# Optimization experiments

Measured on AMD Instinct MI355X. Metric: run time of the kernel, lower is better.

The kernel has to match this reference:

```python
"""Hybrid diffusion / flow-matching backbone layer (DEPTH layers) over latent tokens with an un-noised context prefix.

Each layer is ONE adaLN-modulated pre-RMSNorm sub-layer. A single combined input projection feeds two parallel token-mixer branches:
  A) differential attention (8 heads, two softmax maps per head, learned lambda, QK-norm, 2-D axial rotary on latent tokens)
  B) bidirectional HGRN2 gated linear recurrence with state expansion (8 heads, 128x128 state, learned per-layer forget lower bound, chunkwise form)
Each branch is multiplied by its own SiLU gate path, projected to D_MODEL, merged by per-channel sigmoid gates computed from the
normalised input (Griffin-style), then passed through one output projection and added to the residual with the adaLN gate.

Inputs:  x (BATCH, SEQ, D_MODEL), c (BATCH, D_MODEL), ctx (BATCH, CTX_LEN, D_MODEL), c_ctx (D_MODEL,), plus per-layer weights.
Output:  latent stream (BATCH, SEQ, D_MODEL).
"""
import math
import jax
import jax.numpy as jnp
from jax import lax

D_MODEL = 1024
BATCH = 8
SEQ = 4096
DEPTH = 1

CTX_LEN = 256
GRID_W = 64
A_HEADS = 8
A_DH = 64
A_DV = 2 * A_DH
A_WIDTH = A_HEADS * A_DV
H_HEADS = 8
H_DK = 128
H_DV = 128
H_WIDTH = H_HEADS * H_DV
CHUNK = 64
Q_BLOCK = 128
ROPE_BASE = 10000.0
EPS = 1e-6

IN_COLS = (
    ("attn_k", A_HEADS * 2 * A_DH),
    ("attn_v", A_WIDTH),
    ("hgrn_i", H_WIDTH),
    ("hgrn_f_fwd", H_HEADS * H_DK),
    ("hgrn_f_bwd", H_HEADS * H_DK),
    ("attn_q", A_HEADS * 2 * A_DH),
    ("hgrn_q", H_HEADS * H_DK),
    ("attn_z", A_WIDTH),
    ("hgrn_z", H_WIDTH),
    ("merge_gate", 2 * D_MODEL),
)
IN_WIDTH = (4 * A_HEADS * A_DH + A_WIDTH + H_WIDTH + 3 * H_HEADS * H_DK
            + A_WIDTH + H_WIDTH + 2 * D_MODEL)


def _rms(u, gain):
    uf = u.astype(jnp.float32)
    y = uf * lax.rsqrt(jnp.mean(uf * uf, axis=-1, keepdims=True) + EPS)
    return (y * gain.astype(jnp.float32)).astype(u.dtype)


def _cols(w, name):
    start = 0
    for n, width in IN_COLS:
        if n == name:
            return w[:, start:start + width]
        start += width
    raise KeyError(name)


def _axial_rope(n_tok):
    """cos/sin tables (n_tok, A_DH): first half of each head's dims rotate with row, second half with column."""
    rows = n_tok // GRID_W
    row = jnp.repeat(jnp.arange(rows, dtype=jnp.float32), GRID_W)
    col = jnp.tile(jnp.arange(GRID_W, dtype=jnp.float32), rows)
    half = A_DH // 2
    inv = ROPE_BASE ** (-jnp.arange(0, half, 2, dtype=jnp.float32) / half)
    ar = row[:, None] * inv[None, :]
    ac = col[:, None] * inv[None, :]
    ang = jnp.concatenate([ar, ar, ac, ac], axis=-1)
    return jnp.cos(ang), jnp.sin(ang)


def _rotate_half_axial(u):
    ur, uc = jnp.split(u, 2, axis=-1)
    r1, r2 = jnp.split(ur, 2, axis=-1)
    c1, c2 = jnp.split(uc, 2, axis=-1)
    return jnp.concatenate([-r2, r1, -c2, c1], axis=-1)


def _apply_rope(u, cos, sin):
    return (u * cos + _rotate_half_axial(u) * sin).astype(u.dtype)


def _qk_heads(p, gain):
    """(B, T, H*2*dh) -> per-map RMS-normalised (B, H, 2, T, dh)."""
    B, T, _ = p.shape
    u = _rms(p.reshape(B, T, A_HEADS, 2, A_DH), gain)
    return u.transpose(0, 2, 3, 1, 4)


def _v_heads(p):
    B, T, _ = p.shape
    return p.reshape(B, T, A_HEADS, A_DV).transpose(0, 2, 1, 3)


def _diff_attention(q, k, v, lam):
    """q (B,H,2,Tq,dh) pre-scaled, k (B,H,2,S,dh), v (B,H,S,dv) -> (B,Tq,H,dv).
    Output = (softmax(q1 k1^T) - lam * softmax(q2 k2^T)) v, swept over 128-query blocks."""
    B, H, _, T, dh = q.shape
    nb = T // Q_BLOCK
    qb = q.reshape(B, H, 2, nb, Q_BLOCK, dh).transpose(3, 0, 1, 2, 4, 5)

    def block(qblk):
        s = jnp.einsum("bhmqd,bhmkd->bhmqk", qblk, k).astype(jnp.float32)
        p = jax.nn.softmax(s, axis=-1)
        w = p[:, :, 0] - lam * p[:, :, 1]
        return jnp.einsum("bhqk,bhkd->bhqd", w.astype(v.dtype), v)

    o = lax.map(block, qb)
    return o.transpose(1, 0, 3, 2, 4).reshape(B, T, H, A_DV)


def _lower_bound(p, l):
    """Per-channel forget lower bound for layer l: cumulative softmax over DEPTH+1 levels (grows with l, < 1)."""
    return jnp.cumsum(jax.nn.softmax(p.astype(jnp.float32), axis=0), axis=0)[l]


def _log_forget(a, lb):
    B, T, _ = a.shape
    f = lb + (1.0 - lb) * jax.nn.sigmoid(a.astype(jnp.float32))
    return jnp.log(f).reshape(B, T, H_HEADS, H_DK)


def _hgrn2_scan(q, log_f, v, s0):
    """Chunkwise HGRN2: S_t = diag(f_t) S_{t-1} + (1 - f_t) outer v_t, o_t = S_t^T q_t.
    q, log_f: (B,T,H,dk) (q may be None: state only); v: (B,T,H,dv); s0: (B,H,dk,dv) float32."""
    B, T, H, _ = log_f.shape
    n = T // CHUNK

    def chunks(u):
        return u.astype(jnp.float32).reshape(B, n, CHUNK, H, u.shape[-1]).transpose(1, 0, 3, 2, 4)

    k = -jnp.expm1(log_f.astype(jnp.float32))
    xs = (chunks(log_f), chunks(k), chunks(v))
    if q is not None:
        xs = xs + (chunks(q),)
    mask = jnp.tril(jnp.ones((CHUNK, CHUNK), dtype=bool))[:, :, None]

    def step(S, inp):
        g, kk, vv = inp[:3]
        b = jnp.cumsum(g, axis=2)
        b_end = b[:, :, -1:, :]
        S_new = (jnp.exp(b_end[:, :, 0, :])[..., None] * S
                 + jnp.einsum("bhsk,bhsv->bhkv", kk * jnp.exp(b_end - b), vv))
        if q is None:
            return S_new, None
        qq = inp[3]
        decay = jnp.exp(jnp.where(mask, b[:, :, :, None, :] - b[:, :, None, :, :], -jnp.inf))
        scores = jnp.einsum("bhtk,bhtsk,bhsk->bhts", qq, decay, kk)
        o = (jnp.einsum("bhts,bhsv->bhtv", scores, vv)
             + jnp.einsum("bhtk,bhkv->bhtv", qq * jnp.exp(b), S))
        return S_new, o

    S_fin, o = lax.scan(step, s0, xs)
    if q is None:
        return None, S_fin
    return o.transpose(1, 0, 3, 2, 4).reshape(B, T, H, H_DV), S_fin


def _hgrn2_bidir(q_lat, f_lat, b_lat, v_lat, q_ctx, f_ctx, b_ctx, v_ctx):
    """Forward and backward scans with separate forget gates; context scans first (from zero state),
    each latent scan starts from its direction's final context state; directions are summed."""
    B = v_lat.shape[0]
    s0 = jnp.zeros((B, H_HEADS, H_DK, H_DV), jnp.float32)
    flip = lambda u: jnp.flip(u, axis=1)
    o_cf, s_f = _hgrn2_scan(q_ctx, f_ctx, v_ctx, s0)
    o_cb, s_b = _hgrn2_scan(None if q_ctx is None else flip(q_ctx), flip(b_ctx), flip(v_ctx), s0)
    o_lf, _ = _hgrn2_scan(q_lat, f_lat, v_lat, s_f)
    o_lb, _ = _hgrn2_scan(flip(q_lat), flip(b_lat), flip(v_lat), s_b)
    o_ctx = None if q_ctx is None else o_cf + flip(o_cb)
    return o_lf + flip(o_lb), o_ctx


def _merge(h, W, o_attn, o_hgrn, lam_init, subln_g, hgrn_g, w_ba, w_bh, w_o):
    """Per-head norms, SiLU gate paths, per-branch projections, sigmoid-gated merge, output projection."""
    B, T, _ = h.shape
    ya = (_rms(o_attn, subln_g) * (1.0 - lam_init)).reshape(B, T, A_WIDTH) * jax.nn.silu(h @ _cols(W, "attn_z"))
    yh = _rms(o_hgrn.astype(h.dtype), hgrn_g).reshape(B, T, H_WIDTH) * jax.nn.silu(h @ _cols(W, "hgrn_z"))
    g_a, g_h = jnp.split(jax.nn.sigmoid(h @ _cols(W, "merge_gate")), 2, axis=-1)
    return (g_a * (ya @ w_ba) + g_h * (yh @ w_bh)) @ w_o


def setup_inputs(seed: int = 0) -> dict:
    key = jax.random.key(seed)
    ks = jax.random.split(key, 24)
    D = D_MODEL

    def nrm(k, shape, s):
        return jax.random.normal(k, shape, jnp.float32) * s

    return {
        "x": nrm(ks[0], (BATCH, SEQ, D), 1.0),
        "c": nrm(ks[1], (BATCH, D), 1.0),
        "ctx": nrm(ks[2], (BATCH, CTX_LEN, D), 1.0),
        "c_ctx": nrm(ks[3], (D,), 1.0),
        "w_mod": nrm(ks[4], (DEPTH, D, 3 * D), D ** -0.5),
        "b_mod": nrm(ks[5], (DEPTH, 3 * D), 0.02),
        "norm_gain": 1.0 + nrm(ks[6], (DEPTH, D), 0.02),
        "w_in": nrm(ks[7], (DEPTH, D, IN_WIDTH), D ** -0.5),
        "q_norm_gain": 1.0 + nrm(ks[8], (DEPTH, A_DH), 0.02),
        "k_norm_gain": 1.0 + nrm(ks[9], (DEPTH, A_DH), 0.02),
        "lambda_q1": nrm(ks[10], (DEPTH, A_DH), 0.1),
        "lambda_k1": nrm(ks[11], (DEPTH, A_DH), 0.1),
        "lambda_q2": nrm(ks[12], (DEPTH, A_DH), 0.1),
        "lambda_k2": nrm(ks[13], (DEPTH, A_DH), 0.1),
        "subln_gain": 1.0 + nrm(ks[14], (DEPTH, A_DV), 0.02),
        "hgrn_lb_fwd": nrm(ks[15], (DEPTH + 1, H_HEADS * H_DK), 0.5),
        "hgrn_lb_bwd": nrm(ks[16], (DEPTH + 1, H_HEADS * H_DK), 0.5),
        "hgrn_norm_gain": 1.0 + nrm(ks[17], (DEPTH, H_DV), 0.02),
        "w_br_attn": nrm(ks[18], (DEPTH, A_WIDTH, D), A_WIDTH ** -0.5),
        "w_br_hgrn": nrm(ks[19], (DEPTH, H_WIDTH, D), H_WIDTH ** -0.5),
        "w_out": nrm(ks[20], (DEPTH, D, D), D ** -0.5),
    }


def reference(x, c, ctx, c_ctx, w_mod, b_mod, norm_gain, w_in, q_norm_gain, k_norm_gain,
              lambda_q1, lambda_k1, lambda_q2, lambda_k2, subln_gain, hgrn_lb_fwd, hgrn_lb_bwd,
              hgrn_norm_gain, w_br_attn, w_br_hgrn, w_out):
    B, T, _ = x.shape
    Lc = ctx.shape[1]
    cos, sin = _axial_rope(T)
    q_scale = A_DH ** -0.5
    f32 = jnp.float32
    for l in range(DEPTH):
        last = l == DEPTH - 1
        W = w_in[l]
        lam_init = 0.8 - 0.6 * math.exp(-0.3 * l)
        mod = jax.nn.silu(c) @ w_mod[l] + b_mod[l]
        shift, scale, gate = jnp.split(mod[:, None, :], 3, axis=-1)
        mod_c = jax.nn.silu(c_ctx) @ w_mod[l] + b_mod[l]
        shift_c, scale_c, gate_c = jnp.split(mod_c, 3, axis=-1)
        h = _rms(x, norm_gain[l]) * (1.0 + scale) + shift
        hc = _rms(ctx, norm_gain[l]) * (1.0 + scale_c) + shift_c

        lam = (jnp.exp(jnp.sum(lambda_q1[l].astype(f32) * lambda_k1[l].astype(f32)))
               - jnp.exp(jnp.sum(lambda_q2[l].astype(f32) * lambda_k2[l].astype(f32))) + lam_init)
        k_c = _qk_heads(hc @ _cols(W, "attn_k"), k_norm_gain[l])
        v_c = _v_heads(hc @ _cols(W, "attn_v"))
        q_l = _apply_rope(_qk_heads(h @ _cols(W, "attn_q"), q_norm_gain[l]), cos, sin) * q_scale
        k_l = _apply_rope(_qk_heads(h @ _cols(W, "attn_k"), k_norm_gain[l]), cos, sin)
        v_l = _v_heads(h @ _cols(W, "attn_v"))
        o_a = _diff_attention(q_l, jnp.concatenate([k_c, k_l], axis=3),
                              jnp.concatenate([v_c, v_l], axis=2), lam)

        lb_f = _lower_bound(hgrn_lb_fwd, l)
        lb_b = _lower_bound(hgrn_lb_bwd, l)
        q_h = jax.nn.silu(h @ _cols(W, "hgrn_q")).reshape(B, T, H_HEADS, H_DK)
        f_l = _log_forget(h @ _cols(W, "hgrn_f_fwd"), lb_f)
        b_l = _log_forget(h @ _cols(W, "hgrn_f_bwd"), lb_b)
        v_hl = (h @ _cols(W, "hgrn_i")).reshape(B, T, H_HEADS, H_DV)
        f_c = _log_forget(hc @ _cols(W, "hgrn_f_fwd"), lb_f)
        b_c = _log_forget(hc @ _cols(W, "hgrn_f_bwd"), lb_b)
        v_hc = (hc @ _cols(W, "hgrn_i")).reshape(B, Lc, H_HEADS, H_DV)
        q_hc = None if last else jax.nn.silu(hc @ _cols(W, "hgrn_q")).reshape(B, Lc, H_HEADS, H_DK)
        o_h, o_hc = _hgrn2_bidir(q_h, f_l, b_l, v_hl, q_hc, f_c, b_c, v_hc)

        y = _merge(h, W, o_a, o_h, lam_init, subln_gain[l], hgrn_norm_gain[l],
                   w_br_attn[l], w_br_hgrn[l], w_out[l])
        if not last:
            q_c = _qk_heads(hc @ _cols(W, "attn_q"), q_norm_gain[l]) * q_scale
            o_ac = _diff_attention(q_c, k_c, v_c, lam)
            ctx = ctx + gate_c * _merge(hc, W, o_ac, o_hc, lam_init, subln_gain[l], hgrn_norm_gain[l],
                                        w_br_attn[l], w_br_hgrn[l], w_out[l])
        x = x + gate * y
    return x
```

## Files before the change

### kernel.hip

```cpp
#include <hip/hip_runtime.h>
#include <cstdio>
#include <cstdint>

#ifndef MK_ONE_LAUNCH
#define MK_ONE_LAUNCH 1
#endif

constexpr int NB = 8, T = 4096, D = 1024, LC = 256, S = LC + T, M = NB * T, MC = NB * LC, MALL = NB * S;
constexpr int NH = 8;
constexpr int NIN = 11264;
constexpr float EPS = 1e-6f;
constexpr float LAM_INIT = 0.2f;
constexpr float LOG2E = 1.4426950408889634f;

#define GAS __attribute__((address_space(1)))
#define LAS __attribute__((address_space(3)))
typedef unsigned short bf16_t;
typedef short bf16x8 __attribute__((ext_vector_type(8)));
typedef short s16x4 __attribute__((ext_vector_type(4)));
typedef float f32x4 __attribute__((ext_vector_type(4)));
typedef float f32x2 __attribute__((ext_vector_type(2)));
typedef float f32x16 __attribute__((ext_vector_type(16)));
typedef unsigned u32x4 __attribute__((ext_vector_type(4)));
typedef unsigned u32x2 __attribute__((ext_vector_type(2)));
typedef GAS unsigned gu32;

constexpr size_t MiB = 1u << 20;
constexpr size_t WS_CTL = 0, CTL_ZERO_BYTES = 1 * MiB;
constexpr size_t WS_PAR = 1 * MiB;
constexpr size_t WS_WIN = 2 * MiB;
constexpr size_t WS_WBA = 24 * MiB, WS_WBH = 26 * MiB, WS_WO = 28 * MiB;
constexpr size_t WS_HC = 30 * MiB;
constexpr size_t WS_KALL = 34 * MiB, WS_VALL = 102 * MiB, WS_IALL = 170 * MiB, WS_GF = 238 * MiB, WS_GB = 306 * MiB;
constexpr size_t WS_Q = 374 * MiB, WS_QH = 438 * MiB;
constexpr size_t WS_END = 502 * MiB;
constexpr size_t WS_YA = 34 * MiB, WS_YHH = 98 * MiB, WS_GA = 162 * MiB, WS_GH = 438 * MiB, WS_MM = 290 * MiB;
constexpr size_t OUT_H = 0, OUT_YH = 64 * MiB, OUT_GA = 64 * MiB;
constexpr int PAR_MOD = 0;
constexpr int PAR_LBF = 9 * 3072, PAR_LBB = PAR_LBF + 1024;
constexpr int PAR_ROPE = PAR_LBB + 1024;
constexpr int PAR_SCAL = PAR_ROPE + 2048;
constexpr int CW_BAR = 4096;

constexpr int RING_BYTES = 131072;
constexpr int LDSCTL_OFF = RING_BYTES, MISC_OFF = LDSCTL_OFF + 320;
constexpr int LDS_BYTES = 147456;
constexpr int XS_OFF = 136 * 1024;

#define LDS_WAIT() asm volatile("s_waitcnt lgkmcnt(0)" ::: "memory")
#define VM_WAIT() asm volatile("s_waitcnt vmcnt(0)" ::: "memory")
__device__ __forceinline__ unsigned f2bf(float f) { unsigned u = __builtin_bit_cast(unsigned, f); return (u + 0x7fffu + ((u >> 16) & 1u)) >> 16; }
__device__ __forceinline__ unsigned pk2(float lo, float hi) { return f2bf(lo) | (f2bf(hi) << 16); }
__device__ __forceinline__ float bf2f(unsigned short b) { return __builtin_bit_cast(float, (unsigned)b << 16); }
__device__ __forceinline__ float bflo(unsigned w) { return __builtin_bit_cast(float, w << 16); }
__device__ __forceinline__ float bfhi(unsigned w) { return __builtin_bit_cast(float, w & 0xffff0000u); }
__device__ __forceinline__ unsigned cvt_pk_bf16(float lo, float hi) { unsigned r; asm volatile("v_cvt_pk_bf16_f32 %0, %1, %2" : "=v"(r) : "v"(lo), "v"(hi)); return r; }
__device__ __forceinline__ unsigned pk_f16(float lo, float hi) { _Float16 a = (_Float16)lo, b = (_Float16)hi; return (unsigned)__builtin_bit_cast(unsigned short, a) | ((unsigned)__builtin_bit_cast(unsigned short, b) << 16); }
__device__ __forceinline__ float f16lo(unsigned w) { return (float)__builtin_bit_cast(_Float16, (unsigned short)(w & 0xffffu)); }
__device__ __forceinline__ float f16hi(unsigned w) { return (float)__builtin_bit_cast(_Float16, (unsigned short)(w >> 16)); }
__device__ __forceinline__ float sigmoidf_(float v) { return __builtin_amdgcn_rcpf(1.f + __builtin_amdgcn_exp2f(-v * LOG2E)); }
__device__ __forceinline__ float siluf_(float v) { return v * sigmoidf_(v); }
__device__ __forceinline__ float wave_sum(float v) {
#pragma unroll
    for (int o = 1; o < 64; o <<= 1) v += __shfl_xor(v, o);
    return v;
}

namespace pg8 {
constexpr int BM = 256, BK = 64, HALF = 128, HTB = HALF * BK * 2, STAGE_BYTES = 8 * HTB, NXCD = 8, WGM = 2;
__host__ __device__ __forceinline__ int lds_byte(int r, int c) { const int st = (r >> 4) * 2 + (c >> 5), rr = r & 15, cc = c & 31, ob = rr * 64 + cc * 2; return st * 1024 + (ob ^ (((ob >> 9) & 1) << 5)); }
__host__ __device__ __forceinline__ void stage_rc(int b, int& R, int& C) { const int st = b / 1024, sb = b % 1024, swz = sb ^ (((sb >> 9) & 1) << 5); R = (st >> 1) * 16 + swz / 64; C = (st & 1) * 32 + (swz % 64) / 2; }
__host__ __device__ __forceinline__ int perm32(int rho) { const int n = rho >> 4, i = rho & 15; return 8 * (i >> 2) + 4 * n + (i & 3); }

struct Unit { int pm, pn, kind; const char* A; const char* B; };

__device__ __forceinline__ void tile_map(int wgid_in, int nM, int nN, int& pm, int& pn) {
    const int nwg = nM * nN; int wgid = wgid_in;
    { const int q = nwg / NXCD, r = nwg % NXCD, xcd = wgid % NXCD, off = wgid / NXCD; wgid = (xcd < r ? xcd * (q + 1) : r * (q + 1) + (xcd - r) * q) + off; }
    const int nig = WGM * nN, gid = wgid / nig, fm = gid * WGM, gsz = (nM - fm) < WGM ? (nM - fm) : WGM;
    pm = fm + ((wgid % nig) % gsz); pn = (wgid % nig) / gsz;
}

template <class Epi, class Sched, bool ALIGN_EPI, bool SP2>
__device__ __forceinline__ void gemm_phase(LAS unsigned char* lds, const int K, const Sched& S, const Epi& E) {
    int tid_ = threadIdx.x; asm volatile("" : "+v"(tid_));
    const int tid = tid_, wid = __builtin_amdgcn_readfirstlane(tid >> 6), lane = tid & 63, wr = wid >> 2, wc = wid & 3, fr = lane & 15, fq = lane >> 4;
    const int nt = K / BK;
    unsigned voffA[2], voffB[2];
#pragma unroll
    for (int i = 0; i < 2; ++i) { int R, C; stage_rc(tid * 16 + i * 8192, R, C); const int Rb = Epi::PERM ? ((R & ~31) + perm32(R & 31)) : R;
        voffA[i] = (unsigned)(R * K + C) * 2u; voffB[i] = (unsigned)(Rb * K + C) * 2u; }
    const size_t kstep = (size_t)(BK * 2);
    const size_t hstep = (size_t)HALF * K * 2;
    const unsigned ldsw = (unsigned)wid * 1024u;
    const int aoff = lds_byte(wr * 64 + fr, fq * 8), boff = lds_byte(wc * 32 + fr, fq * 8);
#define PG8_SA(b, h) (((b) * 2 + (h)) * HTB)
#define PG8_SB(b, h) ((4 + (b) * 2 + (h)) * HTB)
#define PG8_STAGE(bufoff, gbase, voff) do { _Pragma("unroll") for (int _i = 0; _i < 2; ++_i) \
        __builtin_amdgcn_global_load_lds((const unsigned*)((const char*)(gbase) + (voff)[_i]), (LAS unsigned*)(lds + (bufoff) + ldsw + _i * 8192), 16, 0, 0); } while (0)
#define PG8_LDA(dst, b, h) do { _Pragma("unroll") for (int m = 0; m < 4; ++m) _Pragma("unroll") for (int k = 0; k < 2; ++k) dst[m][k] = *(const LAS bf16x8*)(lds + PG8_SA(b, h) + aoff + m * 2048 + k * 1024); } while (0)
#define PG8_LDB(dst, b, h) do { _Pragma("unroll") for (int n = 0; n < 2; ++n) _Pragma("unroll") for (int k = 0; k < 2; ++k) dst[n][k] = *(const LAS bf16x8*)(lds + PG8_SB(b, h) + boff + n * 2048 + k * 1024); } while (0)
#define PG8_MMA(ai, bj, At, Bt) do { __builtin_amdgcn_s_setprio(1); _Pragma("unroll") for (int m = 0; m < 4; ++m) _Pragma("unroll") for (int n = 0; n < 2; ++n) _Pragma("unroll") for (int k = 0; k < 2; ++k) \
        acc[ai][bj][m][n] = __builtin_amdgcn_mfma_f32_16x16x32_bf16(Bt[n][k], At[m][k], acc[ai][bj][m][n], 0, 0, 0); __builtin_amdgcn_s_setprio(0); } while (0)
#define PG8_WAIT_V(n) asm volatile("s_waitcnt vmcnt(" #n ")" ::: "memory")
#define PG8_WAIT_L(n) asm volatile("s_waitcnt lgkmcnt(" #n ")" ::: "memory")
#define PG8_BAR __builtin_amdgcn_s_barrier()
#define PG8_SCHED __builtin_amdgcn_sched_barrier(0)
    Unit cur, nxt; int ui = 0;
    if (!S.next(0, cur)) return;
    f32x4 acc[2][2][4][2];
#pragma unroll
    for (int a = 0; a < 2; ++a)
#pragma unroll
        for (int b = 0; b < 2; ++b)
#pragma unroll
            for (int m = 0; m < 4; ++m)
#pragma unroll
                for (int n = 0; n < 2; ++n) acc[a][b][m][n] = (f32x4){0.f, 0.f, 0.f, 0.f};
    bf16x8 At[4][2], B0[2][2], B1[2][2];
    const char* cA = cur.A; const char* cB = cur.B;
    if constexpr (SP2) {
        PG8_STAGE(PG8_SB(0, 0), cB, voffB); PG8_STAGE(PG8_SB(0, 1), cB + hstep, voffB); PG8_STAGE(PG8_SA(0, 0), cA, voffA); PG8_STAGE(PG8_SA(0, 1), cA + hstep, voffA);
        if (wr == 1) PG8_BAR;
        PG8_WAIT_V(2); PG8_BAR;
        PG8_STAGE(PG8_SB(1, 0), cB + kstep, voffB); PG8_STAGE(PG8_SA(1, 0), cA + kstep, voffA); PG8_STAGE(PG8_SB(1, 1), cB + hstep + kstep, voffB);
        PG8_WAIT_V(6); PG8_BAR;
    } else {
        PG8_STAGE(PG8_SB(0, 0), cB, voffB); PG8_STAGE(PG8_SA(0, 0), cA, voffA); PG8_STAGE(PG8_SB(0, 1), cB + hstep, voffB); PG8_STAGE(PG8_SA(0, 1), cA + hstep, voffA);
        if (wr == 1) PG8_BAR;
        PG8_WAIT_V(4); PG8_BAR;
        PG8_STAGE(PG8_SB(1, 0), cB + kstep, voffB); PG8_STAGE(PG8_SA(1, 0), cA + kstep, voffA); PG8_STAGE(PG8_SB(1, 1), cB + hstep + kstep, voffB);
        PG8_WAIT_V(6); PG8_BAR;
    }
    for (;;) {
        const bool has_next = S.next(ui + 1, nxt);
        const char* nA = has_next ? nxt.A : cA; const char* nB = has_next ? nxt.B : cB;
        for (int t = 0; t < nt; t += 2) {
            if constexpr (Epi::MID) { if (t == nt / 2) E.mid(acc, cur, wr, wc, fr, fq); }
            const bool last = (t == nt - 2);
            const char* a1 = cA + (size_t)(t + 1) * kstep;
            const char* a2 = last ? nA : cA + (size_t)(t + 2) * kstep; const char* b2 = last ? nB : cB + (size_t)(t + 2) * kstep;
            const char* a3 = a2 + kstep; const char* b3 = b2 + kstep;
            if constexpr (SP2) {
            PG8_LDB(B0, 0, 0); PG8_LDB(B1, 0, 1); PG8_SCHED; PG8_LDA(At, 0, 0); PG8_STAGE(PG8_SA(1, 1), a1 + hstep, voffA);
            PG8_WAIT_V(8); PG8_WAIT_L(0); PG8_BAR; PG8_MMA(0, 0, At, B0); PG8_MMA(0, 1, At, B1); PG8_BAR; PG8_SCHED;
            PG8_LDA(At, 0, 1); PG8_STAGE(PG8_SB(0, 0), b2, voffB); PG8_STAGE(PG8_SB(0, 1), b2 + hstep, voffB); PG8_STAGE(PG8_SA(0, 0), a2, voffA);
            PG8_WAIT_V(8); PG8_WAIT_L(0); PG8_BAR; PG8_MMA(1, 0, At, B0); PG8_MMA(1, 1, At, B1); PG8_BAR; PG8_SCHED;
            PG8_LDB(B0, 1, 0); PG8_LDB(B1, 1, 1); PG8_SCHED; PG8_LDA(At, 1, 0); PG8_STAGE(PG8_SA(0, 1), a2 + hstep, voffA);
            PG8_WAIT_V(8); PG8_WAIT_L(0); PG8_BAR; PG8_MMA(0, 0, At, B0); PG8_MMA(0, 1, At, B1); PG8_BAR; PG8_SCHED;
            PG8_LDA(At, 1, 1); PG8_STAGE(PG8_SB(1, 0), b3, voffB); PG8_STAGE(PG8_SB(1, 1), b3 + hstep, voffB); PG8_STAGE(PG8_SA(1, 0), a3, voffA);
            PG8_WAIT_V(8); PG8_WAIT_L(0); PG8_BAR; PG8_MMA(1, 0, At, B0); PG8_MMA(1, 1, At, B1); PG8_BAR; PG8_SCHED;
            } else {
            PG8_LDB(B0, 0, 0); PG8_SCHED; PG8_LDA(At, 0, 0); PG8_STAGE(PG8_SA(1, 1), a1 + hstep, voffA);
            PG8_WAIT_L(8); PG8_BAR; PG8_WAIT_L(0); PG8_MMA(0, 0, At, B0); PG8_BAR; PG8_SCHED;
            PG8_LDB(B1, 0, 1); PG8_STAGE(PG8_SB(0, 0), b2, voffB);
            PG8_BAR; PG8_WAIT_L(0); PG8_MMA(0, 1, At, B1); PG8_BAR;
            PG8_LDA(At, 0, 1); PG8_STAGE(PG8_SA(0, 0), a2, voffA);
            PG8_BAR; PG8_WAIT_L(0); PG8_MMA(1, 0, At, B0); PG8_BAR; PG8_SCHED;
            PG8_STAGE(PG8_SB(0, 1), b2 + hstep, voffB);
            PG8_WAIT_V(6); PG8_BAR; PG8_MMA(1, 1, At, B1); PG8_BAR;
            PG8_LDB(B0, 1, 0); PG8_SCHED; PG8_LDA(At, 1, 0); PG8_STAGE(PG8_SA(0, 1), a2 + hstep, voffA);
            PG8_WAIT_L(8); PG8_BAR; PG8_WAIT_L(0); PG8_MMA(0, 0, At, B0); PG8_BAR; PG8_SCHED;
            PG8_LDB(B1, 1, 1); PG8_STAGE(PG8_SB(1, 0), b3, voffB);
            PG8_BAR; PG8_WAIT_L(0); PG8_MMA(0, 1, At, B1); PG8_BAR;
            PG8_LDA(At, 1, 1); PG8_STAGE(PG8_SA(1, 0), a3, voffA);
            PG8_BAR; PG8_WAIT_L(0); PG8_MMA(1, 0, At, B0); PG8_BAR; PG8_SCHED;
            PG8_STAGE(PG8_SB(1, 1), b3 + hstep, voffB);
            PG8_WAIT_V(6); PG8_BAR; PG8_MMA(1, 1, At, B1); PG8_BAR;
            }
        }
        if constexpr (ALIGN_EPI) { if (wr == 0) PG8_BAR; }
        E(acc, cur, wr, wc, fr, fq);
        if (!has_next) break;
#pragma unroll
        for (int a = 0; a < 2; ++a)
#pragma unroll
            for (int b = 0; b < 2; ++b)
#pragma unroll
                for (int m = 0; m < 4; ++m)
#pragma unroll
                    for (int n = 0; n < 2; ++n) acc[a][b][m][n] = (f32x4){0.f, 0.f, 0.f, 0.f};
        cur = nxt; cA = nA; cB = nB; ++ui;
        if constexpr (ALIGN_EPI) { if (wr == 1) PG8_BAR; }
    }
    PG8_WAIT_V(0);
    if constexpr (!ALIGN_EPI) { if (wr == 0) PG8_BAR; }
    PG8_BAR;
#undef PG8_SA
#undef PG8_SB
#undef PG8_STAGE
#undef PG8_LDA
#undef PG8_LDB
#undef PG8_MMA
#undef PG8_WAIT_V
#undef PG8_WAIT_L
#undef PG8_BAR
#undef PG8_SCHED
}
}

#define XB_TMO      128
#define XB_XCNT(j)  (256  + 64 * (j))
#define XB_XSUB(j)  (1280 + 64 * (j))
#define XB_XGEN(j)  (2304 + 64 * (j))
#define XB_TOP      3328
#define XB_TOPGEN   3392
#define XCD_BAR_WORDS 3456
#define XB_SPIN_CAP (1u << 20)
__device__ __forceinline__ unsigned xb_ld(unsigned* p)              { return __hip_atomic_load(p, __ATOMIC_RELAXED, __HIP_MEMORY_SCOPE_AGENT); }
__device__ __forceinline__ unsigned xb_add(unsigned* p, unsigned v) { return __hip_atomic_fetch_add(p, v, __ATOMIC_RELAXED, __HIP_MEMORY_SCOPE_AGENT); }
__device__ __forceinline__ unsigned xb_xcc_id() { return (unsigned)__builtin_amdgcn_s_getreg((3 << 11) | 20) & 0xFu; }
#define XB_SPIN(cond, bar) do { unsigned _sp = 0; while (cond) { __builtin_amdgcn_s_sleep(1); \
    if ((++_sp & 255u) == 0u) { if (xb_ld(&(bar)[XB_TMO])) break; if (_sp > XB_SPIN_CAP) { atomicAdd(&(bar)[XB_TMO], 1u); break; } } } } while (0)
struct XcdBarrier { unsigned* bar; unsigned x; volatile LAS unsigned* st; };
__device__ __forceinline__ XcdBarrier xcd_barrier_post(unsigned* bar, volatile LAS unsigned* st) {
    XcdBarrier b; b.bar = bar; b.x = xb_xcc_id(); b.st = st;
    if (threadIdx.x == 0) (void)xb_add(&bar[XB_XCNT(b.x)], 1u);
    return b;
}
__device__ __forceinline__ void xcd_barrier_complete(unsigned* bar, unsigned x, unsigned& nloc, unsigned& nx) {
    const unsigned G = gridDim.x * gridDim.y * gridDim.z;
    unsigned sum, cnt, mine, sp = 0u;
    for (;;) {
        sum = 0u; cnt = 0u; mine = 0u;
#pragma unroll
        for (unsigned j = 0; j < 16; ++j) { const unsigned c = xb_ld(&bar[XB_XCNT(j)]); sum += c; cnt += (c > 0u) ? 1u : 0u; mine = (j == x) ? c : mine; }
        if (sum == G) break;
        __builtin_amdgcn_s_sleep(1);
        if ((++sp & 255u) == 0u) { if (xb_ld(&bar[XB_TMO])) break; if (sp > XB_SPIN_CAP) { atomicAdd(&bar[XB_TMO], 1u); break; } }
    }
    nloc = mine > 0u ? mine : 1u; nx = cnt > 0u ? cnt : 1u;
}
__device__ __forceinline__ void xcd_barrier(const XcdBarrier& b) {
    asm volatile("s_waitcnt vmcnt(0)" ::: "memory");
    __syncthreads();
    if (threadIdx.x == 0) {
        unsigned* bar = b.bar;
        __builtin_amdgcn_s_waitcnt(0);
        unsigned nloc = b.st[0], nx = b.st[1];
        if (nloc == 0u) { xcd_barrier_complete(bar, b.x, nloc, nx); b.st[0] = nloc; b.st[1] = nx; }
        const unsigned old = xb_add(&bar[XB_XSUB(b.x)], 1u);
        const unsigned gen = old / nloc;
        if (old + 1u == (gen + 1u) * nloc) {
            __builtin_amdgcn_fence(__ATOMIC_RELEASE, "agent");
            asm volatile("s_waitcnt vmcnt(0)" ::: "memory");
            const unsigned og = xb_add(&bar[XB_TOP], 1u);
            const unsigned tg = og / nx;
            if (og + 1u == (tg + 1u) * nx) xb_add(&bar[XB_TOPGEN], 1u);
            else XB_SPIN(xb_ld(&bar[XB_TOPGEN]) == tg, bar);
            __builtin_amdgcn_fence(__ATOMIC_ACQUIRE, "agent");
            xb_add(&bar[XB_XGEN(b.x)], 1u);
            asm volatile("s_waitcnt vmcnt(0)" ::: "memory");
        } else {
            XB_SPIN(xb_ld(&bar[XB_XGEN(b.x)]) == gen, bar);
            __builtin_amdgcn_fence(__ATOMIC_ACQUIRE, "agent");
            asm volatile("s_waitcnt vmcnt(0)" ::: "memory");
        }
    }
    __syncthreads();
}

struct Args { const float* in[21]; float* out; unsigned char* ws; int ph_lo, ph_hi; };
struct Frame {
    LAS unsigned char* lds; unsigned char* ldsg;
    int tid, lane, wave, vcu, G;
    const float* in[21]; unsigned char* ws; unsigned char* outb; float* par;
};
enum { IN_X = 0, IN_C, IN_CTX, IN_CCTX, IN_WMOD, IN_BMOD, IN_NG, IN_WIN, IN_QG, IN_KG, IN_LQ1, IN_LK1, IN_LQ2, IN_LK2, IN_SUBG, IN_LBF, IN_LBB, IN_HG, IN_WBA, IN_WBH, IN_WO };

__device__ __forceinline__ int qk_slot(int l) { return 128 * ((l >> 5) & 1) + 32 * (l >> 6) + 8 * ((l >> 2) & 3) + 4 * ((l >> 4) & 1) + (l & 3); }
template <bool QKPERM>
__device__ __forceinline__ void p0_transpose_item(const float* W, int K, int N, bf16_t* WT, LAS float* scr, int item, int lane, const int opitch) {
    const int nblk = N / 32, kb = item / nblk, nb = item % nblk, k0 = 64 * kb, n0 = 32 * nb;
    float wv[32];
#pragma unroll
    for (int i = 0; i < 32; ++i) wv[i] = W[(size_t)(k0 + 2 * i + (lane >> 5)) * N + n0 + (lane & 31)];
#pragma unroll
    for (int i = 0; i < 32; ++i) scr[(2 * i + (lane >> 5)) * 33 + (lane & 31)] = wv[i];
    LDS_WAIT(); asm volatile("" ::: "memory");
    const int c = lane & 7;
#pragma unroll
    for (int j = 0; j < 4; ++j) { const int n = (lane >> 3) + 8 * j; const LAS float* s = scr + (8 * c) * 33 + n;
        u32x4 o; o.x = pk2(s[0 * 33], s[1 * 33]); o.y = pk2(s[2 * 33], s[3 * 33]); o.z = pk2(s[4 * 33], s[5 * 33]); o.w = pk2(s[6 * 33], s[7 * 33]);
        int nd = n0 + n; if constexpr (QKPERM) { if (nd < 1024 || (nd >= 5120 && nd < 6144)) nd = (nd & ~255) + qk_slot(nd & 255); }
        *(GAS u32x4*)(WT + (size_t)nd * opitch + k0 + 8 * c) = o; }
    LDS_WAIT(); asm volatile("" ::: "memory");
}
__device__ __forceinline__ void p0_weights(Frame& F) {
    {
        LAS float* scr = (LAS float*)(F.lds + F.wave * 16384);
        const int gw = F.vcu * 8 + F.wave, NGW = F.G * 8;
        constexpr int I_IN = (D / 64) * (NIN / 32), I_SQ = (D / 64) * (D / 32);
        constexpr int NITEMS = I_IN + 3 * I_SQ;
        for (int it = gw; it < NITEMS; it += NGW) {
            int r = it;
            if (r < I_IN) { p0_transpose_item<true>(F.in[IN_WIN], D, NIN, (bf16_t*)(F.ws + WS_WIN), scr, r, F.lane, D); continue; } r -= I_IN;
            if (r < I_SQ) { p0_transpose_item<false>(F.in[IN_WBA], D, D, (bf16_t*)(F.ws + WS_WBA), scr, r, F.lane, 2 * D); continue; } r -= I_SQ;
            if (r < I_SQ) { p0_transpose_item<false>(F.in[IN_WBH], D, D, (bf16_t*)(F.ws + WS_WBA) + D, scr, r, F.lane, 2 * D); continue; } r -= I_SQ;
            p0_transpose_item<false>(F.in[IN_WO], D, D, (bf16_t*)(F.ws + WS_WO), scr, r, F.lane, D);
        }
    }
}
__device__ __forceinline__ void p0a(Frame& F) {
    const int j = (int)blockIdx.x;
    if (j < 96) {
        LAS float* sc = (LAS float*)F.lds;
        LAS float* red = (LAS float*)(F.lds + 40960);
        { float cv[18];
#pragma unroll
          for (int q = 0; q < 18; ++q) { const int i = F.tid + 512 * q, k = i & 1023; cv[q] = (q < 16) ? F.in[IN_C][(q >> 1) * 1024 + k] : F.in[IN_CCTX][k]; }
#pragma unroll
          for (int q = 0; q < 18; ++q) sc[F.tid + 512 * q] = cv[q] / (1.f + __expf(-cv[q])); }
        __syncthreads();
        const int col = F.tid & 31, ks = F.tid >> 5, n = 32 * j + col;
        float acc[9];
#pragma unroll
        for (int r = 0; r < 9; ++r) acc[r] = 0.f;
        const float* wm = F.in[IN_WMOD];
        for (int kb = 0; kb < 64; kb += 16) {
            float w[16];
#pragma unroll
            for (int u = 0; u < 16; ++u) w[u] = wm[(size_t)(ks * 64 + kb + u) * 3072 + n];
#pragma unroll
            for (int u = 0; u < 16; ++u) { const int k = ks * 64 + kb + u;
#pragma unroll
                for (int r = 0; r < 9; ++r) acc[r] += sc[r * 1024 + k] * w[u]; } }
#pragma unroll
        for (int r = 0; r < 9; ++r) red[(ks * 9 + r) * 32 + col] = acc[r];
        __syncthreads();
        if (F.tid < 288) { const int r = F.tid >> 5, c2 = F.tid & 31; float s = 0.f;
#pragma unroll
            for (int q = 0; q < 16; ++q) s += red[(q * 9 + r) * 32 + c2];
            F.par[PAR_MOD + r * 3072 + 32 * j + c2] = s + F.in[IN_BMOD][32 * j + c2]; }
        __syncthreads();
    } else if (j == 96) {
        for (int i = F.tid; i < 1024; i += 512) {
            { const float p0 = F.in[IN_LBF][i], p1 = F.in[IN_LBF][1024 + i]; F.par[PAR_LBF + i] = 1.f / (1.f + expf(p1 - p0)); }
            { const float p0 = F.in[IN_LBB][i], p1 = F.in[IN_LBB][1024 + i]; F.par[PAR_LBB + i] = 1.f / (1.f + expf(p1 - p0)); }
            { const int pos = i >> 4, fi = i & 15; const double inv = exp(-(double)(2 * fi) / 32.0 * log(10000.0)); const double ang = (double)pos * inv;
              F.par[PAR_ROPE + 2 * i] = (float)cos(ang); F.par[PAR_ROPE + 2 * i + 1] = (float)sin(ang); }
        }
        if (F.tid < 64) {
            const int l = F.tid;
            const float d1 = wave_sum(F.in[IN_LQ1][l] * F.in[IN_LK1][l]), d2 = wave_sum(F.in[IN_LQ2][l] * F.in[IN_LK2][l]);
            float mq = fabsf(F.in[IN_QG][l]), mk = fabsf(F.in[IN_KG][l]);
#pragma unroll
            for (int o = 1; o < 64; o <<= 1) { mq = fmaxf(mq, __shfl_xor(mq, o)); mk = fmaxf(mk, __shfl_xor(mk, o)); }
            if (l == 0) { F.par[PAR_SCAL] = expf(d1) - expf(d2) + LAM_INIT; F.par[PAR_SCAL + 1] = 8.f * mq * mk * LOG2E * 1.01f; }
        }
    }
}
__device__ __forceinline__ void p0b(Frame& F) {
    const int gw = F.vcu * 8 + F.wave, NGW = F.G * 8;
    const GAS f32x4* gn = (const GAS f32x4*)F.in[IN_NG] + F.lane;
    for (int m0 = gw; m0 < M + MC; m0 += 2 * NGW) {
        f32x4 v[2][4]; float rstd[2]; const int mm[2] = {m0, m0 + NGW};
#pragma unroll
        for (int q = 0; q < 2; ++q) { const int m = mm[q] < M + MC ? mm[q] : m0; const float* xrow = (m < M) ? F.in[IN_X] + (size_t)m * D : F.in[IN_CTX] + (size_t)(m - M) * D;
            const GAS f32x4* xr = (const GAS f32x4*)xrow + F.lane;
#pragma unroll
            for (int j = 0; j < 4; ++j) v[q][j] = xr[64 * j]; }
#pragma unroll
        for (int q = 0; q < 2; ++q) { float s = 0.f;
#pragma unroll
            for (int j = 0; j < 4; ++j) s += (v[q][j].x * v[q][j].x + v[q][j].y * v[q][j].y) + (v[q][j].z * v[q][j].z + v[q][j].w * v[q][j].w);
            rstd[q] = 1.f / sqrtf(wave_sum(s) * (1.f / D) + EPS); }
#pragma unroll
        for (int q = 0; q < 2; ++q) { const int m = mm[q]; if (m >= M + MC) break;
            const bool lat = m < M; const int mr = lat ? (m >> 12) : 8;
            bf16_t* orow = lat ? (bf16_t*)(F.outb + OUT_H) + (size_t)m * D : (bf16_t*)(F.ws + WS_HC) + (size_t)(m - M) * D;
            const GAS f32x4* sh = (const GAS f32x4*)(F.par + PAR_MOD + mr * 3072) + F.lane;
            const GAS f32x4* scl = (const GAS f32x4*)(F.par + PAR_MOD + mr * 3072 + 1024) + F.lane;
            GAS u32x2* o8 = (GAS u32x2*)orow + F.lane;
#pragma unroll
            for (int j = 0; j < 4; ++j) { const f32x4 g = gn[64 * j], a = scl[64 * j], b = sh[64 * j];
                const f32x4 h = v[q][j] * rstd[q] * g * (a + 1.f) + b;
                u32x2 w; w.x = pk2(h.x, h.y); w.y = pk2(h.z, h.w); o8[64 * j] = w; } }
    }
}

struct SchedIn {
    int G, c; const char* H; const char* HC; const char* W;
    __device__ __forceinline__ bool next(int i, pg8::Unit& u) const {
        const int L = i * G + c; constexpr int NLAT = 128 * 28, NCTX = 8 * 20;
        if (L >= NLAT + NCTX) return false;
        if (L < NLAT) { pg8::tile_map(L, 128, 28, u.pm, u.pn); u.kind = 0; u.A = H + (size_t)u.pm * (256 * 1024 * 2); }
        else { const int r = L - NLAT; u.pm = r & 7; u.pn = r >> 3; u.kind = 1; u.A = HC + (size_t)u.pm * (256 * 1024 * 2); }
        u.B = W + (size_t)u.pn * (256 * 1024 * 2); return true;
    }
};
template <int MODE> struct EpiProbe {
    static constexpr bool PERM = true, MID = false;
    unsigned char* scratch;
    __device__ __forceinline__ void operator()(const f32x4 (&acc)[2][2][4][2], const pg8::Unit& u, int wr, int wc, int fr, int fq) const {
        if constexpr (MODE == 3) {
#pragma unroll
            for (int ai = 0; ai < 2; ++ai)
#pragma unroll
                for (int bj = 0; bj < 2; ++bj)
#pragma unroll
                    for (int m = 0; m < 4; ++m) asm volatile("" :: "v"(acc[ai][bj][m][0]), "v"(acc[ai][bj][m][1]));
            return; }
        bf16_t* base = (bf16_t*)scratch; const int row0 = (u.pm & 127) * 256 + wr * 64 + fr, cg0 = (u.pn & 3) * 256 + wc * 32 + 8 * fq;
#pragma unroll
        for (int ai = 0; ai < 2; ++ai)
#pragma unroll
            for (int m = 0; m < 4; ++m) { bf16_t* rowp = base + (size_t)(row0 + ai * 128 + m * 16) * 1024 + cg0;
#pragma unroll
                for (int bj = 0; bj < 2; ++bj) { const f32x4 v0 = acc[ai][bj][m][0], v1 = acc[ai][bj][m][1]; u32x4 w;
                    w.x = cvt_pk_bf16(v0[0], v0[1]); w.y = cvt_pk_bf16(v0[2], v0[3]); w.z = cvt_pk_bf16(v1[0], v1[1]); w.w = cvt_pk_bf16(v1[2], v1[3]);
                    *(u32x4*)(rowp + bj * 128) = w; } }
    }
};
struct EpiIn {
    static constexpr bool PERM = true, MID = false;
    unsigned char* ws; const float* par; const float* kgain; const float* qgain;
    __device__ __forceinline__ void qk_epi(const f32x4 (&acc)[2][2][4][2], const pg8::Unit& u, int wr, int wc, int fr, int fq, const bool isq) const {
        const int head = (u.pn & 3) * 2 + (wc >> 1), map = wc & 1;
        const float gs = isq ? 0.125f * LOG2E : 1.f; const float* gp = (isq ? qgain : kgain) + 4 * fq;
        const bool rope = (u.kind == 0);
        unsigned char* ub; int rs;
        if (isq) { ub = ws + WS_Q + ((size_t)(u.pm * 256 + wr * 64) * 1024 + head * 128 + map * 64) * 2; rs = 1024; }
        else { const int bb = rope ? (u.pm >> 4) : u.pm, s0 = rope ? LC + (u.pm & 15) * 256 : 0; ub = ws + WS_KALL + (((size_t)(bb * NH + head) * S + s0 + wr * 64) * 128 + map * 64) * 2; rs = 128; }
        const unsigned loff = (unsigned)(fr * rs + 4 * fq) * 2u;
#pragma unroll
        for (int ai = 0; ai < 2; ++ai)
#pragma unroll
            for (int m = 0; m < 4; ++m) {
                const int lr = ai * 128 + wr * 64 + m * 16 + fr;
                float ss = 0.f;
#pragma unroll
                for (int bj = 0; bj < 2; ++bj)
#pragma unroll
                    for (int n = 0; n < 2; ++n) { const f32x4 x = acc[ai][bj][m][n]; ss += (x[0] * x[0] + x[1] * x[1]) + (x[2] * x[2] + x[3] * x[3]); }
                ss += __shfl_xor(ss, 16); ss += __shfl_xor(ss, 32);
                const float rstd = gs / sqrtf(ss * (1.f / 64.f) + EPS);
                const int tpos = (u.pm & 15) * 256 + lr;
                unsigned char* rowp = ub + (size_t)((ai * 128 + m * 16) * rs * 2) + loff;
#pragma unroll
                for (int bj = 0; bj < 2; ++bj) {
                    f32x4 a = acc[ai][bj][m][0] * rstd * *(const f32x4*)(gp + 32 * bj), bq = acc[ai][bj][m][1] * rstd * *(const f32x4*)(gp + 32 * bj + 16);
                    if (rope) { const int pos = bj ? (tpos & 63) : (tpos >> 6);
                        const f32x4 c0 = *(const f32x4*)(par + PAR_ROPE + pos * 32 + 8 * fq), c1 = *(const f32x4*)(par + PAR_ROPE + pos * 32 + 8 * fq + 4);
                        const f32x4 cs = (f32x4){c0[0], c0[2], c1[0], c1[2]}, sn = (f32x4){c0[1], c0[3], c1[1], c1[3]};
                        const f32x4 a2 = a * cs - bq * sn; bq = bq * cs + a * sn; a = a2; }
                    u32x2 w0, w1; w0.x = cvt_pk_bf16(a[0], a[1]); w0.y = cvt_pk_bf16(a[2], a[3]); w1.x = cvt_pk_bf16(bq[0], bq[1]); w1.y = cvt_pk_bf16(bq[2], bq[3]);
                    *(u32x2*)(rowp + 64 * bj) = w0; *(u32x2*)(rowp + 64 * bj + 32) = w1; }
            }
    }
    __device__ __forceinline__ void operator()(const f32x4 (&acc)[2][2][4][2], const pg8::Unit& u, int wr, int wc, int fr, int fq) const {
        const int grp = u.pn >> 2, cg0 = (u.pn & 3) * 256 + wc * 32 + 8 * fq;
        if (grp == 0 || grp == 5) { qk_epi(acc, u, wr, wc, fr, fq, grp == 5); return; }
        unsigned char* ub; size_t hstride;
        { const int hd0 = (u.pn & 3) * 2;
          if (grp < 5) { const int bb = (u.kind == 0) ? (u.pm >> 4) : u.pm, s0 = (u.kind == 0) ? LC + (u.pm & 15) * 256 : 0;
              ub = ws + WS_KALL + (size_t)grp * (68 * MiB) + (((size_t)(bb * NH + hd0) * S + s0 + wr * 64) * 128 + wc * 32) * 2; hstride = (size_t)S * 256; }
          else { ub = ws + WS_QH + (((size_t)((u.pm >> 4) * NH + hd0) * T + (u.pm & 15) * 256 + wr * 64) * 128 + wc * 32) * 2; hstride = (size_t)T * 256; } }
        const unsigned loff = (unsigned)(fr * 128 + 8 * fq) * 2u;
        f32x4 lb[2][2];
        if (grp == 3 || grp == 4) {
            const float* lbp = par + (grp == 3 ? PAR_LBF : PAR_LBB) + cg0;
#pragma unroll
            for (int bj = 0; bj < 2; ++bj)
#pragma unroll
                for (int n = 0; n < 2; ++n) lb[bj][n] = *(const f32x4*)(lbp + bj * 128 + 4 * n);
        }
#pragma unroll
        for (int ai = 0; ai < 2; ++ai)
#pragma unroll
            for (int m = 0; m < 4; ++m) { unsigned char* rowp = ub + (size_t)((ai * 128 + m * 16) * 256) + loff;
#pragma unroll
                for (int bj = 0; bj < 2; ++bj) { f32x4 v0 = acc[ai][bj][m][0], v1 = acc[ai][bj][m][1]; u32x4 w;
                    if (grp == 3 || grp == 4) {
#pragma unroll
                        for (int e = 0; e < 4; ++e) { v0[e] = __logf(lb[bj][0][e] + (1.f - lb[bj][0][e]) * sigmoidf_(v0[e])); v1[e] = __logf(lb[bj][1][e] + (1.f - lb[bj][1][e]) * sigmoidf_(v1[e])); }
                        w.x = pk_f16(v0[0], v0[1]); w.y = pk_f16(v0[2], v0[3]); w.z = pk_f16(v1[0], v1[1]); w.w = pk_f16(v1[2], v1[3]);
                    } else {
                        if (grp == 6) {
#pragma unroll
                            for (int e = 0; e < 4; ++e) { v0[e] = siluf_(v0[e]); v1[e] = siluf_(v1[e]); }
                        }
                        w.x = cvt_pk_bf16(v0[0], v0[1]); w.y = cvt_pk_bf16(v0[2], v0[3]); w.z = cvt_pk_bf16(v1[0], v1[1]); w.w = cvt_pk_bf16(v1[2], v1[3]);
                    }
                    *(u32x4*)(rowp + bj * hstride) = w; } }
    }
};

namespace attn {
constexpr int LDK = 128, KVBLK = 64;
constexpr int SHM_V = KVBLK * 128 * 2, SHM_K = KVBLK * 128 * 2;
#define KSWZ(row, colB) ((row) * 256 + ((colB) ^ (((row) & 15) << 4)))
#define SBAR() __builtin_amdgcn_sched_barrier(0)
__device__ __forceinline__ int crow(int r, int hi) { return (r & 3) + 8 * (r >> 2) + 4 * hi; }
__device__ __forceinline__ void expA_(f32x16& p0) {
#pragma unroll
    for (int r = 0; r < 16; ++r) p0[r] = __builtin_amdgcn_exp2f(p0[r]);
}
template <bool NOEXP>
__device__ __forceinline__ void finishSM_(f32x16& p0, f32x16& p1, float& l_reg, bf16x8& pa0, bf16x8& pa1, bf16x8& pa2, bf16x8& pa3) {
    if constexpr (!NOEXP) {
#pragma unroll
    for (int r = 0; r < 16; ++r) p1[r] = __builtin_amdgcn_exp2f(p1[r]); }
    float ps = 0;
#pragma unroll
    for (int r = 0; r < 16; ++r) ps += p0[r];
#pragma unroll
    for (int r = 0; r < 16; ++r) ps += p1[r];
    l_reg += ps;
#define PK4(P, BASE, OUT) do { unsigned a0 = cvt_pk_bf16(P[BASE + 0], P[BASE + 1]), a1 = cvt_pk_bf16(P[BASE + 2], P[BASE + 3]);   \
    unsigned b0 = cvt_pk_bf16(P[BASE + 4], P[BASE + 5]), b1 = cvt_pk_bf16(P[BASE + 6], P[BASE + 7]);                              \
    auto r0 = __builtin_amdgcn_permlane32_swap(a0, b0, false, false); auto r1 = __builtin_amdgcn_permlane32_swap(a1, b1, false, false); \
    u32x4 w = {r0[0], r1[0], r0[1], r1[1]}; OUT = *reinterpret_cast<bf16x8*>(&w); } while (0)
    PK4(p0, 0, pa0); PK4(p0, 8, pa1); PK4(p1, 0, pa2); PK4(p1, 8, pa3);
#undef PK4
}
__device__ __forceinline__ void qkt_(f32x16& p0, f32x16& p1, const char* Ks, const bf16x8* qr, int r32, int hi, int mapcol) {
    p0 = f32x16{}; p1 = f32x16{};
#pragma unroll
    for (int d0 = 0; d0 < 4; ++d0) { const int cb = mapcol + (d0 * 16 + hi * 8) * 2;
        const bf16x8 b0 = *reinterpret_cast<const bf16x8*>(Ks + KSWZ(r32, cb));
        const bf16x8 b1 = *reinterpret_cast<const bf16x8*>(Ks + KSWZ(32 + r32, cb));
        p0 = __builtin_amdgcn_mfma_f32_32x32x16_bf16(b0, qr[d0], p0, 0, 0, 0); p1 = __builtin_amdgcn_mfma_f32_32x32x16_bf16(b1, qr[d0], p1, 0, 0, 0); }
}
__device__ __forceinline__ int v_st(int k, int c) { const int kk = (k & ~0xC) | ((k & 4) << 1) | ((k & 8) >> 1); return ((kk >> 3) * 4 + (c >> 5)) * 512 + ((kk & 7) * 32 + (c & 31)) * 2; }
__device__ __forceinline__ int v_rd_base(int lane) { return ((lane & 3) << 3) | (((lane >> 2) & 3) << 6) | (((lane >> 4) & 1) << 5) | (((lane >> 5) & 1) << 8); }
constexpr int v_rd_off(int d0, int ks, int half) { return d0 * 512 + ks * 4096 + half * 2048; }
typedef short v4i16_t __attribute__((ext_vector_type(4)));
template <int OFF> __device__ __forceinline__ s16x4 tr_read(int vb) {
    return __builtin_bit_cast(s16x4, __builtin_amdgcn_ds_read_tr16_b64_v4i16((LAS v4i16_t*)(unsigned)(vb + OFF)));
}
struct VFrag { s16x4 l0, h0, l1, h1, l2, h2, l3, h3; };
template <int D0> __device__ __forceinline__ void v_reads(VFrag& f, int vb) {
    f.l0 = tr_read<v_rd_off(D0, 0, 0)>(vb); f.h0 = tr_read<v_rd_off(D0, 0, 1)>(vb); f.l1 = tr_read<v_rd_off(D0, 1, 0)>(vb); f.h1 = tr_read<v_rd_off(D0, 1, 1)>(vb);
    f.l2 = tr_read<v_rd_off(D0, 2, 0)>(vb); f.h2 = tr_read<v_rd_off(D0, 2, 1)>(vb); f.l3 = tr_read<v_rd_off(D0, 3, 0)>(vb); f.h3 = tr_read<v_rd_off(D0, 3, 1)>(vb);
}
__device__ __forceinline__ void pv_mma(f32x16& od, const VFrag& f, bf16x8 pa0, bf16x8 pa1, bf16x8 pa2, bf16x8 pa3) {
#define PK(L, H) (bf16x8){L[0], L[1], L[2], L[3], H[0], H[1], H[2], H[3]}
    od = __builtin_amdgcn_mfma_f32_32x32x16_bf16(pa0, PK(f.l0, f.h0), od, 0, 0, 0);
    od = __builtin_amdgcn_mfma_f32_32x32x16_bf16(pa1, PK(f.l1, f.h1), od, 0, 0, 0);
    od = __builtin_amdgcn_mfma_f32_32x32x16_bf16(pa2, PK(f.l2, f.h2), od, 0, 0, 0);
    od = __builtin_amdgcn_mfma_f32_32x32x16_bf16(pa3, PK(f.l3, f.h3), od, 0, 0, 0);
#undef PK
}
__device__ __forceinline__ void pv_d0_(f32x16* o, int vb, bf16x8 pa0, bf16x8 pa1, bf16x8 pa2, bf16x8 pa3) {
    VFrag fa, fb;
    v_reads<0>(fa, vb); v_reads<1>(fb, vb);
    __builtin_amdgcn_sched_group_barrier(0x100, 16, 0);
    pv_mma(o[0], fa, pa0, pa1, pa2, pa3);
    v_reads<2>(fa, vb); pv_mma(o[1], fb, pa0, pa1, pa2, pa3);
    v_reads<3>(fb, vb); pv_mma(o[2], fa, pa0, pa1, pa2, pa3);
    pv_mma(o[3], fb, pa0, pa1, pa2, pa3);
}
__device__ __forceinline__ void glds16(const void* gsrc, unsigned lds_dst) { unsigned keep;
    asm volatile("s_mov_b32 %0, m0\n\ts_mov_b32 m0, %2\n\ts_nop 0\n\tglobal_load_lds_dwordx4 %1, off\n\ts_mov_b32 m0, %0" : "=&s"(keep) : "v"(gsrc), "s"(lds_dst) : "memory"); }
template <int ABL>
__device__ __forceinline__ void attn_unit(const bf16_t* Qb, bf16_t* Ob, const bf16_t* __restrict__ Kh, const bf16_t* __restrict__ Vh, const float lam, const float shift2, const float* __restrict__ subg, char* lds, LAS unsigned char* ldsl) {
#define qkt(P0, P1, ...) do { if constexpr (ABL & 4) { P0 = f32x16{}; P1 = f32x16{}; asm volatile("" : "+v"(P0), "+v"(P1)); } else { attn::qkt_(P0, P1, __VA_ARGS__); } } while (0)
#define expA(P0) do { if constexpr (!(ABL & 2)) attn::expA_(P0); } while (0)
#define finishSM(...) attn::finishSM_<(ABL & 2) != 0>(__VA_ARGS__)
#define pv_d0(o, vb, a0, a1, a2, a3) do { if constexpr (ABL & 1) { asm volatile("" :: "v"(a0), "v"(a1), "v"(a2), "v"(a3)); } else { attn::pv_d0_(o, vb, a0, a1, a2, a3); } } while (0)
    int tid_ = threadIdx.x; asm volatile("" : "+v"(tid_));
    const int tid = tid_, wid = __builtin_amdgcn_readfirstlane(tid >> 6), lane = tid & 63, r32 = lane & 31, hi = lane >> 5, map = wid >> 2, wq = wid & 3;
    float l_reg = 0; f32x16 o[4] = {}; bf16x8 qr[4];
    const bf16_t* Qw = Qb + (size_t)(wq * 32 + r32) * 1024 + map * 64 + hi * 8;
#pragma unroll
    for (int d0 = 0; d0 < 4; ++d0) qr[d0] = *reinterpret_cast<const bf16x8*>(Qw + d0 * 16);
    const int mapcol = map * 128;
    const int vb0 = (int)(uintptr_t)lds + v_rd_base(lane);
    constexpr int SLOT = SHM_V + SHM_K;
    unsigned ksrc[2], vsrc[2];
#pragma unroll
    for (int i = 0; i < 2; ++i) {
        { const int row = 8 * wid + 4 * i + (lane >> 4), c = (lane & 15) ^ (row & 15); ksrc[i] = (unsigned)(row * 256 + c * 16); }
        { const int sub = 4 * wid + 2 * i + (lane >> 5), kk = (sub >> 2) * 8 + ((lane >> 2) & 7), key = (kk & ~0xC) | ((kk & 4) << 1) | ((kk & 8) >> 1), c = (sub & 3) * 32 + (lane & 3) * 8;
          vsrc[i] = (unsigned)(key * 256 + c * 2); }
    }
    const unsigned ldsw = (unsigned)wid * 2048u, lds0 = (unsigned)(uintptr_t)lds;
#define DMA(t) do { if constexpr (ABL & 8) break; const char* vt_ = (const char*)Vh + (size_t)(t) * (KVBLK * LDK * 2); const char* kt_ = (const char*)Kh + (size_t)(t) * (KVBLK * LDK * 2); const unsigned so_ = (unsigned)((t) & 3) * SLOT + ldsw; \
    _Pragma("unroll") for (int i_ = 0; i_ < 2; ++i_) { \
        glds16(vt_ + vsrc[i_], (unsigned)__builtin_amdgcn_readfirstlane((int)(lds0 + so_ + i_ * 1024))); \
        glds16(kt_ + ksrc[i_], (unsigned)__builtin_amdgcn_readfirstlane((int)(lds0 + so_ + SHM_V + i_ * 1024))); } } while (0)
#define WAITBAR(N) asm volatile("s_waitcnt vmcnt(" #N ") lgkmcnt(0)\n\ts_barrier" ::: "memory")
    f32x16 pA0, pA1, pB0, pB1; bf16x8 pa0, pa1, pa2, pa3; constexpr int NT = S / KVBLK;
#define SL(t) (((t) & 3) * SLOT)
    DMA(0); DMA(1); WAITBAR(4);
    if (map == 0) {
        DMA(2); qkt(pA0, pA1, lds + SHM_V, qr, r32, hi, mapcol); expA(pA0);
#pragma unroll 1
        for (int j = 1; j + 1 < NT; j += 2) {
            WAITBAR(4); if (j + 2 < NT) DMA(j + 2);
            qkt(pB0, pB1, lds + SL(j) + SHM_V, qr, r32, hi, mapcol);
            finishSM(pA0, pA1, l_reg, pa0, pa1, pa2, pa3);
            pv_d0(o, vb0 + SL(j - 1), pa0, pa1, pa2, pa3); expA(pB0);
            if (j + 3 < NT) { WAITBAR(4); DMA(j + 3); } else { WAITBAR(0); }
            qkt(pA0, pA1, lds + SL(j + 1) + SHM_V, qr, r32, hi, mapcol);
            finishSM(pB0, pB1, l_reg, pa0, pa1, pa2, pa3);
            pv_d0(o, vb0 + SL(j), pa0, pa1, pa2, pa3); expA(pA0);
        }
        WAITBAR(0);
        qkt(pB0, pB1, lds + SL(NT - 1) + SHM_V, qr, r32, hi, mapcol);
        finishSM(pA0, pA1, l_reg, pa0, pa1, pa2, pa3);
        pv_d0(o, vb0 + SL(NT - 2), pa0, pa1, pa2, pa3); expA(pB0);
        finishSM(pB0, pB1, l_reg, pa0, pa1, pa2, pa3);
        pv_d0(o, vb0 + SL(NT - 1), pa0, pa1, pa2, pa3);
    } else {
        DMA(2); qkt(pA0, pA1, lds + SHM_V, qr, r32, hi, mapcol); expA(pA0); finishSM(pA0, pA1, l_reg, pa0, pa1, pa2, pa3);
#pragma unroll 1
        for (int j = 1; j < NT; ++j) {
            if (j + 2 < NT) { WAITBAR(4); DMA(j + 2); } else { WAITBAR(0); }
            pv_d0(o, vb0 + SL(j - 1), pa0, pa1, pa2, pa3);
            qkt(pA0, pA1, lds + SL(j) + SHM_V, qr, r32, hi, mapcol); expA(pA0);
            finishSM(pA0, pA1, l_reg, pa0, pa1, pa2, pa3);
        }
        pv_d0(o, vb0 + SL(NT - 1), pa0, pa1, pa2, pa3);
    }
#undef SL
#undef DMA
#undef WAITBAR
    { auto rr = __builtin_amdgcn_permlane32_swap(__float_as_uint(l_reg), __float_as_uint(l_reg), false, false); l_reg = __uint_as_float(rr[0]) + __uint_as_float(rr[1]); }
    const int lane_e = (int)__builtin_amdgcn_mbcnt_hi(~0u, __builtin_amdgcn_mbcnt_lo(~0u, 0u)), r32e = lane_e & 31, hie = lane_e >> 5;
    float* wsf = (float*)(lds + XS_OFF) + wid * 64;
    if (hie == 0) wsf[r32e] = l_reg;
    asm volatile("s_waitcnt lgkmcnt(0)" ::: "memory");
    float rli[16];
#pragma unroll
    for (int r = 0; r < 16; ++r) rli[r] = __builtin_amdgcn_rcpf(wsf[crow(r, hie)]);
    __syncthreads();
    float* exch = (float*)lds + (size_t)wq * 4096 + lane_e;
    if (map == 1) {
#pragma unroll
        for (int r = 0; r < 16; ++r) { const float sc2 = lam * rli[r];
#pragma unroll
            for (int d0 = 0; d0 < 4; ++d0) exch[(r * 4 + d0) * 64] = o[d0][r] * sc2; }
    }
    __syncthreads();
    if (map == 0) {
        float sg[4];
#pragma unroll
        for (int d0 = 0; d0 < 4; ++d0) sg[d0] = subg[32 * d0 + r32e] * (1.f - LAM_INIT);
#pragma unroll
        for (int r = 0; r < 16; ++r) {
            float v[4]; float ss = 0.f;
#pragma unroll
            for (int d0 = 0; d0 < 4; ++d0) { v[d0] = o[d0][r] * rli[r] - exch[(r * 4 + d0) * 64]; ss += v[d0] * v[d0]; }
            ss += __shfl_xor(ss, 1); ss += __shfl_xor(ss, 2); ss += __shfl_xor(ss, 4); ss += __shfl_xor(ss, 8); ss += __shfl_xor(ss, 16);
            const float rstd = 1.f / sqrtf(ss * (1.f / 128.f) + EPS);
            bf16_t* srow = (bf16_t*)(lds + 65536 + wq * 8704 + crow(r, hie) * 272) + r32e;
#pragma unroll
            for (int d0 = 0; d0 < 4; ++d0) srow[32 * d0] = (bf16_t)f2bf(v[d0] * rstd * sg[d0]);
        }
        asm volatile("s_waitcnt lgkmcnt(0)" ::: "memory");
#pragma unroll
        for (int i = 0; i < 8; ++i) { const int row = 4 * i + (lane_e >> 4), ch = lane_e & 15;
            const u32x4 val = *(const u32x4*)(lds + 65536 + wq * 8704 + row * 272 + ch * 16);
            *(u32x4*)(Ob + (size_t)(wq * 32 + row) * 1024 + ch * 8) = val; }
    }
    __syncthreads();
#undef qkt
#undef expA
#undef finishSM
#undef pv_d0
}
#undef KSWZ
#undef SBAR
}

namespace hg {
typedef short v4i16_t __attribute__((ext_vector_type(4)));
constexpr int PITCH = 288, APITCH = 160;
constexpr int OFF_QT = 0, OFF_KT = 64 * PITCH, OFF_VV = 2 * 64 * PITCH, OFF_ASC = 3 * 64 * PITCH, OFF_OB = OFF_ASC + 64 * APITCH, OFF_TOT = OFF_OB + 64 * PITCH, OFF_C1 = OFF_TOT + 4096, OFF_C2 = OFF_C1 + 512, OFF_D = OFF_C2 + 512, OFF_VV2 = OFF_D + 512, OFF_QST = OFF_VV2 + 64 * PITCH, OFF_END = OFF_QST + 512 * 32;
static_assert(OFF_END <= RING_BYTES, "hgrn LDS");
__device__ __forceinline__ bf16x8 trpair(const LAS unsigned char* p) {
    const s16x4 lo = __builtin_bit_cast(s16x4, __builtin_amdgcn_ds_read_tr16_b64_v4i16((LAS v4i16_t*)p));
    const s16x4 hi = __builtin_bit_cast(s16x4, __builtin_amdgcn_ds_read_tr16_b64_v4i16((LAS v4i16_t*)(p + 8 * PITCH)));
    return (bf16x8){lo[0], lo[1], lo[2], lo[3], hi[0], hi[1], hi[2], hi[3]};
}
__device__ __forceinline__ int prow(int t) { return (t & ~12) | ((t & 4) << 1) | ((t & 8) >> 1); }
constexpr int QPITCH = 272;
struct HgRegs { u32x4 ga, gb, qa, qb, va, vb; };
struct HgG { u32x4 ga, gb; };
#define HG_ROW(p) ((dir == 0) ? (p) : ((p) < LC ? (LC - 1 - (p)) : (S + LC - 1 - (p))))
template <int ABL>
__device__ __forceinline__ void hg_prefetch(HgRegs& R, const int c, const int dir, const int t0, const int oc, const unsigned short* G, const unsigned short* I, const unsigned short* QH) {
    if constexpr (ABL & 4) return;
    const int r0 = HG_ROW(c * 64 + t0), r1 = HG_ROW(c * 64 + t0 + 1);
    R.ga = __builtin_nontemporal_load((const u32x4*)(G + (size_t)r0 * 128 + 8 * oc)); R.gb = __builtin_nontemporal_load((const u32x4*)(G + (size_t)r1 * 128 + 8 * oc));
    R.va = __builtin_nontemporal_load((const u32x4*)(I + (size_t)r0 * 128 + 8 * oc)); R.vb = __builtin_nontemporal_load((const u32x4*)(I + (size_t)r1 * 128 + 8 * oc));
    { const int q0 = c >= LC / 64 ? r0 - LC : 0, q1 = c >= LC / 64 ? r1 - LC : 0;
      R.qa = __builtin_nontemporal_load((const u32x4*)(QH + (size_t)q0 * 128 + 8 * oc)); R.qb = __builtin_nontemporal_load((const u32x4*)(QH + (size_t)q1 * 128 + 8 * oc)); }
}
#define HG_BAR() asm volatile("s_waitcnt lgkmcnt(0)\n\ts_barrier" ::: "memory")
__device__ __forceinline__ void hg_prefix(const HgG& R, float (&inc)[8], float (&ex)[8], const int lg) {
#pragma unroll
    for (int ep = 0; ep < 4; ++ep) {
#pragma unroll
        for (int hh = 0; hh < 2; ++hh) { const int e = 2 * ep + hh;
            const float s = (hh ? f16hi(R.ga[ep]) : f16lo(R.ga[ep])) + (hh ? f16hi(R.gb[ep]) : f16lo(R.gb[ep]));
            const float p1 = __builtin_bit_cast(float, __builtin_amdgcn_mov_dpp(__builtin_bit_cast(int, s), 0x90, 0xf, 0xf, false));
            const float s2 = (lg >= 1) ? s + p1 : s;
            const float p2 = __builtin_bit_cast(float, __builtin_amdgcn_mov_dpp(__builtin_bit_cast(int, s2), 0x44, 0xf, 0xf, false));
            inc[e] = (lg >= 2) ? s2 + p2 : s2; ex[e] = inc[e] - s; } }
}
__device__ __forceinline__ void hg_e1(const HgG& R, LAS unsigned char* lds, const int w, const int oc, const int lg) {
    float inc[8], ex[8]; hg_prefix(R, inc, ex, lg);
    if (lg == 3) { *(LAS f32x4*)(lds + OFF_TOT + (w * 128 + 8 * oc) * 4) = (f32x4){inc[0], inc[1], inc[2], inc[3]}; *(LAS f32x4*)(lds + OFF_TOT + (w * 128 + 8 * oc + 4) * 4) = (f32x4){inc[4], inc[5], inc[6], inc[7]}; }
}
__device__ __forceinline__ void hg_e2(const HgG& R, LAS unsigned char* lds, const int tid, const int w, const int oc, const int lg, const int t0) {
    float inc[8], ex[8]; hg_prefix(R, inc, ex, lg);
    const u32x4 qa = *(const LAS u32x4*)(lds + OFF_QST + tid * 32), qb = *(const LAS u32x4*)(lds + OFF_QST + tid * 32 + 16);
    u32x4 oq0, oq1, ok0, ok1;
#pragma unroll
    for (int ep = 0; ep < 4; ++ep) {
        float cum0 = 0.f, cum1 = 0.f, off0 = 0.f, off1 = 0.f, bm0 = 0.f, bm1 = 0.f;
#pragma unroll
        for (int k = 0; k < 8; ++k) { const f32x2 t = *(const LAS f32x2*)(lds + OFF_TOT + (k * 128 + 8 * oc + 2 * ep) * 4);
            if (k == w) { off0 = cum0; off1 = cum1; } cum0 += t.x; cum1 += t.y; if (k == 3) { bm0 = cum0; bm1 = cum1; } }
        const float xa0 = f16lo(R.ga[ep]), xa1 = f16hi(R.ga[ep]), xb0 = f16lo(R.gb[ep]), xb1 = f16hi(R.gb[ep]);
        const float ba0 = off0 + ex[2 * ep] + xa0, ba1 = off1 + ex[2 * ep + 1] + xa1, bb0 = ba0 + xb0, bb1 = ba1 + xb1;
        const float eaa0 = __builtin_amdgcn_exp2f(fminf(ba0 - bm0, 80.f) * LOG2E), eaa1 = __builtin_amdgcn_exp2f(fminf(ba1 - bm1, 80.f) * LOG2E);
        const float eab0 = __builtin_amdgcn_exp2f(fminf(bb0 - bm0, 80.f) * LOG2E), eab1 = __builtin_amdgcn_exp2f(fminf(bb1 - bm1, 80.f) * LOG2E);
        const float eba0 = __builtin_amdgcn_exp2f(fminf(bm0 - ba0, 80.f) * LOG2E), eba1 = __builtin_amdgcn_exp2f(fminf(bm1 - ba1, 80.f) * LOG2E);
        const float ebb0 = __builtin_amdgcn_exp2f(fminf(bm0 - bb0, 80.f) * LOG2E), ebb1 = __builtin_amdgcn_exp2f(fminf(bm1 - bb1, 80.f) * LOG2E);
        const float ka0 = 1.f - __builtin_amdgcn_exp2f(xa0 * LOG2E), ka1 = 1.f - __builtin_amdgcn_exp2f(xa1 * LOG2E), kb0 = 1.f - __builtin_amdgcn_exp2f(xb0 * LOG2E), kb1 = 1.f - __builtin_amdgcn_exp2f(xb1 * LOG2E);
        oq0[ep] = cvt_pk_bf16(bflo(qa[ep]) * eaa0, bfhi(qa[ep]) * eaa1); oq1[ep] = cvt_pk_bf16(bflo(qb[ep]) * eab0, bfhi(qb[ep]) * eab1);
        ok0[ep] = cvt_pk_bf16(ka0 * eba0, ka1 * eba1); ok1[ep] = cvt_pk_bf16(kb0 * ebb0, kb1 * ebb1);
        if (w == 0 && lg == 0) {
            *(LAS f32x2*)(lds + OFF_C1 + (8 * oc + 2 * ep) * 4) = (f32x2){__builtin_amdgcn_exp2f(bm0 * LOG2E), __builtin_amdgcn_exp2f(bm1 * LOG2E)};
            *(LAS f32x2*)(lds + OFF_C2 + (8 * oc + 2 * ep) * 4) = (f32x2){__builtin_amdgcn_exp2f((cum0 - bm0) * LOG2E), __builtin_amdgcn_exp2f((cum1 - bm1) * LOG2E)};
            *(LAS f32x2*)(lds + OFF_D + (8 * oc + 2 * ep) * 4) = (f32x2){__builtin_amdgcn_exp2f(cum0 * LOG2E), __builtin_amdgcn_exp2f(cum1 * LOG2E)}; }
        __builtin_amdgcn_sched_barrier(0); }
    const int pt0 = prow(t0);
    *(LAS u32x4*)(lds + OFF_QT + t0 * QPITCH + 16 * oc) = oq0; *(LAS u32x4*)(lds + OFF_QT + (t0 + 1) * QPITCH + 16 * oc) = oq1;
    *(LAS u32x4*)(lds + OFF_KT + pt0 * PITCH + 16 * oc) = ok0; *(LAS u32x4*)(lds + OFF_KT + (pt0 + 1) * PITCH + 16 * oc) = ok1;
}
__device__ __forceinline__ void hg_stash(const HgRegs& RN, HgG& R, const int cn, LAS unsigned char* lds, const int tid, const int oc, const int t0) {
    const int pt0 = prow(t0), vv = (cn & 1) ? OFF_VV2 : OFF_VV;
    R.ga = RN.ga; R.gb = RN.gb;
    *(LAS u32x4*)(lds + vv + pt0 * PITCH + 16 * oc) = RN.va; *(LAS u32x4*)(lds + vv + (pt0 + 1) * PITCH + 16 * oc) = RN.vb;
    *(LAS u32x4*)(lds + OFF_QST + tid * 32) = RN.qa; *(LAS u32x4*)(lds + OFF_QST + tid * 32 + 16) = RN.qb;
}
template <int ABL>
__device__ __forceinline__ void hg_chunk(const int c, HgG& R, f32x4 (&St)[8], const int b, const int h, const int dir, unsigned short* G, const unsigned short* I, const unsigned short* QH, unsigned short* scratch, LAS unsigned char* lds,
                                         const int w, const int lane_in) {
    const bool lat = c >= LC / 64, more = c + 1 < S / 64;
    int lane = lane_in; asm volatile("" : "+v"(lane));
    int l15 = lane & 15, g = lane >> 4, q4 = l15 >> 2, p4 = lane & 3, oc = lane >> 2, lg = lane & 3, t0 = 2 * (4 * w + lg), tid = w * 64 + lane;
    HgRegs RN;
    if (c + 2 < S / 64) hg_prefetch<ABL>(RN, c + 2, dir, t0, oc, G, I, QH);
    if (more) hg_e1(R, lds, w, oc, lg);
    f32x4 o[4];
    const int trb = ((g >> 1) * 16 + (g & 1) * 4 + q4) * PITCH;
    if (lat) {
#pragma unroll 1
        for (int n = w; n < 10; n += 8) {
            const int ti = (n >= 6) ? 3 : (n >= 3) ? 2 : (n >= 1) ? 1 : 0, sj = n - (ti * (ti + 1)) / 2;
            bf16x8 ka[4], qb[4];
#pragma unroll
            for (int ks = 0; ks < 4; ++ks) { ka[ks] = *(const LAS bf16x8*)(lds + OFF_KT + (16 * sj + prow(l15)) * PITCH + (32 * ks + 8 * g) * 2); qb[ks] = *(const LAS bf16x8*)(lds + OFF_QT + (16 * ti + l15) * QPITCH + (32 * ks + 8 * g) * 2); }
            f32x4 a = (f32x4){0.f, 0.f, 0.f, 0.f};
#pragma unroll
            for (int ks = 0; ks < 4; ++ks) a = __builtin_amdgcn_mfma_f32_16x16x32_bf16(ka[ks], qb[ks], a, 0, 0, 0);
            if (sj == ti) {
#pragma unroll
                for (int r = 0; r < 4; ++r) if (4 * g + r > l15) a[r] = 0.f; }
            u32x2 pw; pw.x = cvt_pk_bf16(a[0], a[1]); pw.y = cvt_pk_bf16(a[2], a[3]);
            *(LAS u32x2*)(lds + OFF_ASC + (16 * ti + l15) * APITCH + (16 * sj + 4 * g) * 2) = pw;
        }
#define HG_LOADA(ks_, dst) do { _Pragma("unroll") for (int ti = 0; ti < 4; ++ti) { \
            const u32x2 alo_ = *(const LAS u32x2*)(lds + OFF_QT + (16 * ti + l15) * QPITCH + (32 * (ks_) + 4 * g) * 2), ahi_ = *(const LAS u32x2*)(lds + OFF_QT + (16 * ti + l15) * QPITCH + (32 * (ks_) + 16 + 4 * g) * 2); \
            dst[ti] = (u32x4){alo_.x, alo_.y, ahi_.x, ahi_.y}; } } while (0)
#pragma unroll
        for (int ks = 0; ks < 4; ++ks) {
            const f32x4 ca = *(const LAS f32x4*)(lds + OFF_C1 + (32 * ks + 4 * g) * 4), cb = *(const LAS f32x4*)(lds + OFF_C1 + (32 * ks + 16 + 4 * g) * 4);
            u32x4 aw[4];
            HG_LOADA(ks, aw);
            const f32x4 sa = St[2 * ks] * ca, sb = St[2 * ks + 1] * cb;
            u32x4 bw; bw.x = cvt_pk_bf16(sa[0], sa[1]); bw.y = cvt_pk_bf16(sa[2], sa[3]); bw.z = cvt_pk_bf16(sb[0], sb[1]); bw.w = cvt_pk_bf16(sb[2], sb[3]);
            const bf16x8 bs = __builtin_bit_cast(bf16x8, bw);
#pragma unroll
            for (int ti = 0; ti < 4; ++ti) o[ti] = __builtin_amdgcn_mfma_f32_16x16x32_bf16(__builtin_bit_cast(bf16x8, aw[ti]), bs, ks == 0 ? (f32x4){0.f, 0.f, 0.f, 0.f} : o[ti], 0, 0, 0);
        }
#undef HG_LOADA
    }
    bf16x8 vf[2];
#pragma unroll
    for (int kk = 0; kk < 2; ++kk) vf[kk] = trpair(lds + ((c & 1) ? OFF_VV2 : OFF_VV) + 32 * kk * PITCH + trb + (16 * w + 4 * p4) * 2);
#pragma unroll
    for (int blk = 0; blk < 8; ++blk) {
        f32x4 tt = (f32x4){0.f, 0.f, 0.f, 0.f};
#pragma unroll
        for (int kk = 0; kk < 2; ++kk) { const bf16x8 ka = trpair(lds + OFF_KT + 32 * kk * PITCH + trb + (16 * blk + 4 * p4) * 2);
            tt = __builtin_amdgcn_mfma_f32_16x16x32_bf16(ka, vf[kk], tt, 0, 0, 0); }
        const f32x4 dd = *(const LAS f32x4*)(lds + OFF_D + (16 * blk + 4 * g) * 4), cc = *(const LAS f32x4*)(lds + OFF_C2 + (16 * blk + 4 * g) * 4);
        St[blk] = dd * St[blk] + cc * tt;
        if (blk == 3) __builtin_amdgcn_sched_barrier(0);
    }
    asm volatile("s_waitcnt lgkmcnt(0)\n\ts_barrier" : "+v"(St[0]), "+v"(St[1]), "+v"(St[2]), "+v"(St[3]), "+v"(St[4]), "+v"(St[5]), "+v"(St[6]), "+v"(St[7]) :: "memory");
    lane = lane_in; asm volatile("" : "+v"(lane));
    l15 = lane & 15; g = lane >> 4; q4 = l15 >> 2; p4 = lane & 3; oc = lane >> 2; lg = lane & 3; t0 = 2 * (4 * w + lg); tid = w * 64 + lane;
    const int vrow = tid >> 3, vpc = tid & 7;
    if (more) hg_e2(R, lds, tid, w, oc, lg, t0);
    if (lat) {
        bf16x8 af[6];
        af[0] = *(const LAS bf16x8*)(lds + OFF_ASC + (l15) * APITCH + (8 * g) * 2); af[1] = *(const LAS bf16x8*)(lds + OFF_ASC + (16 + l15) * APITCH + (8 * g) * 2);
        af[2] = *(const LAS bf16x8*)(lds + OFF_ASC + (32 + l15) * APITCH + (8 * g) * 2); af[3] = *(const LAS bf16x8*)(lds + OFF_ASC + (32 + l15) * APITCH + (32 + 8 * g) * 2);
        af[4] = *(const LAS bf16x8*)(lds + OFF_ASC + (48 + l15) * APITCH + (8 * g) * 2); af[5] = *(const LAS bf16x8*)(lds + OFF_ASC + (48 + l15) * APITCH + (32 + 8 * g) * 2);
        o[0] = __builtin_amdgcn_mfma_f32_16x16x32_bf16(af[0], vf[0], o[0], 0, 0, 0); o[1] = __builtin_amdgcn_mfma_f32_16x16x32_bf16(af[1], vf[0], o[1], 0, 0, 0);
        o[2] = __builtin_amdgcn_mfma_f32_16x16x32_bf16(af[2], vf[0], o[2], 0, 0, 0); o[3] = __builtin_amdgcn_mfma_f32_16x16x32_bf16(af[4], vf[0], o[3], 0, 0, 0);
        o[2] = __builtin_amdgcn_mfma_f32_16x16x32_bf16(af[3], vf[1], o[2], 0, 0, 0); o[3] = __builtin_amdgcn_mfma_f32_16x16x32_bf16(af[5], vf[1], o[3], 0, 0, 0);
#pragma unroll
        for (int ti = 0; ti < 4; ++ti)
#pragma unroll
            for (int r = 0; r < 4; ++r) *(LAS unsigned short*)(lds + OFF_OB + (16 * ti + 4 * g + r) * PITCH + (16 * w + l15) * 2) = (unsigned short)f2bf(o[ti][r]);
    }
    HG_BAR();
    if (c + 2 < S / 64) hg_stash(RN, R, c + 2, lds, tid, oc, t0);
    if (lat) { const int r_ = HG_ROW(c * 64 + vrow); u32x4* d_ = scratch ? (u32x4*)(scratch + ((size_t)b * T + (r_ - LC)) * 1024 + h * 128 + vpc * 16) : (u32x4*)(G + (size_t)r_ * 128 + vpc * 16);
        __builtin_nontemporal_store(*(const LAS u32x4*)(lds + OFF_OB + vrow * PITCH + vpc * 32), d_); __builtin_nontemporal_store(*(const LAS u32x4*)(lds + OFF_OB + vrow * PITCH + vpc * 32 + 16), d_ + 1); }
}
template <int ABL>
__device__ __forceinline__ void hgrn_unit(const int b, const int h, const int dir, unsigned char* ws, LAS unsigned char* lds, unsigned short* scratch) {
    int tid_ = threadIdx.x; asm volatile("" : "+v"(tid_));
    const int tid = tid_, w = __builtin_amdgcn_readfirstlane(tid >> 6), lane = tid & 63, l15 = lane & 15, g = lane >> 4, q4 = l15 >> 2, p4 = lane & 3;
    unsigned short* G = (unsigned short*)(ws + (dir == 0 ? WS_GF : WS_GB)) + (size_t)(b * NH + h) * S * 128;
    const unsigned short* I = (const unsigned short*)(ws + WS_IALL) + (size_t)(b * NH + h) * S * 128;
    const unsigned short* QH = (const unsigned short*)(ws + WS_QH) + (size_t)(b * NH + h) * T * 128;
    f32x4 St[8];
#pragma unroll
    for (int k = 0; k < 8; ++k) St[k] = (f32x4){0.f, 0.f, 0.f, 0.f};
    { unsigned z = 0u; asm volatile("" : "+v"(z));
      for (int i = tid; i < 64 * APITCH / 16; i += 512) *(LAS u32x4*)(lds + OFF_ASC + i * 16) = (u32x4){z, z, z, z}; }
    const int oc = lane >> 2, lg = lane & 3, t0 = 2 * (4 * w + lg);
    HgRegs RA, RB;
    hg_prefetch<ABL>(RA, 0, dir, t0, oc, G, I, QH); hg_prefetch<ABL>(RB, 1, dir, t0, oc, G, I, QH);
    __syncthreads();
    HgG R;
    hg_stash(RA, R, 0, lds, tid, oc, t0);
    hg_e1(R, lds, w, oc, lg); HG_BAR(); hg_e2(R, lds, tid, w, oc, lg, t0); HG_BAR();
    hg_stash(RB, R, 1, lds, tid, oc, t0);
#pragma unroll 1
    for (int c = 0; c < S / 64; ++c) hg_chunk<ABL>(c, R, St, b, h, dir, G, I, QH, scratch, lds, w, lane);
    __syncthreads();
}
#undef HG_ROW
}


struct SchedZ {
    int G, c; const char* H; const char* W;
    __device__ __forceinline__ bool next(int i, pg8::Unit& u) const {
        const int L = i * G + c; if (L >= 128 * 12) return false;
        pg8::tile_map(L, 128, 12, u.pm, u.pn); if (u.pn >= 8) u.pn += 4;
        u.kind = 0; u.A = H + (size_t)u.pm * (256 * 1024 * 2); u.B = W + (size_t)u.pn * (256 * 1024 * 2); return true;
    }
};
struct EpiZ {
    static constexpr bool PERM = true, MID = false;
    unsigned char* ws; const float* hgain; LAS unsigned char* lds; unsigned char* outb;
    __device__ __forceinline__ void operator()(const f32x4 (&acc)[2][2][4][2], const pg8::Unit& u, int wr, int wc, int fr, int fq) const {
        const int grp = u.pn >> 2, cg0 = (u.pn & 3) * 256 + wc * 32 + 8 * fq;
        bf16_t* dst = (grp == 2 ? (bf16_t*)(outb + OUT_GA) : (bf16_t*)(ws + (grp < 2 ? WS_YA : WS_GH))) + (grp == 1 ? 1024 : 0); const int dp = grp < 2 ? 2048 : 1024;
        const int row0 = u.pm * 256 + wr * 64 + fr;
        if (grp == 1) {
            const size_t hb = ((size_t)((u.pm >> 4) * NH + (u.pn & 3) * 2) * S + LC + (u.pm & 15) * 256 + wr * 64 + fr) * 128 + wc * 32 + 8 * fq;
            const bf16_t* of = (const bf16_t*)(ws + WS_GF) + hb; const bf16_t* ob = (const bf16_t*)(ws + WS_GB) + hb;
            LAS float* xs = (LAS float*)(lds + XS_OFF);
#pragma unroll
            for (int ai = 0; ai < 2; ++ai)
#pragma unroll
                for (int m = 0; m < 4; ++m)
#pragma unroll
                    for (int bj = 0; bj < 2; ++bj) { const size_t o_ = (size_t)(ai * 128 + m * 16) * 128 + (size_t)bj * S * 128;
                        const u32x4 a = *(const u32x4*)(of + o_), b = *(const u32x4*)(ob + o_);
                        const float s0 = bflo(a.x) + bflo(b.x), s1 = bfhi(a.x) + bfhi(b.x), s2 = bflo(a.y) + bflo(b.y), s3 = bfhi(a.y) + bfhi(b.y), s4 = bflo(a.z) + bflo(b.z), s5 = bfhi(a.z) + bfhi(b.z), s6 = bflo(a.w) + bflo(b.w), s7 = bfhi(a.w) + bfhi(b.w);
                        float ss = (s0 * s0 + s1 * s1) + (s2 * s2 + s3 * s3) + (s4 * s4 + s5 * s5) + (s6 * s6 + s7 * s7);
                        ss += __shfl_xor(ss, 16); ss += __shfl_xor(ss, 32);
                        if (fq == 0) xs[((ai * 128 + wr * 64 + m * 16 + fr) * 2 + bj) * 4 + wc] = ss; }
            asm volatile("s_waitcnt lgkmcnt(0)" ::: "memory"); __builtin_amdgcn_s_barrier(); asm volatile("" ::: "memory");
            const f32x4 g0 = *(const f32x4*)(hgain + wc * 32 + 8 * fq), g1 = *(const f32x4*)(hgain + wc * 32 + 8 * fq + 4);
#pragma unroll
            for (int ai = 0; ai < 2; ++ai)
#pragma unroll
                for (int m = 0; m < 4; ++m) { const size_t off = (size_t)(row0 + ai * 128 + m * 16) * dp + cg0;
#pragma unroll
                    for (int bj = 0; bj < 2; ++bj) { const size_t o_ = (size_t)(ai * 128 + m * 16) * 128 + (size_t)bj * S * 128;
                        const f32x4 p = *(const LAS f32x4*)(xs + ((ai * 128 + wr * 64 + m * 16 + fr) * 2 + bj) * 4);
                        const float rstd = 1.f / sqrtf(((p[0] + p[1]) + (p[2] + p[3])) * (1.f / 128.f) + EPS);
                        const u32x4 a = *(const u32x4*)(of + o_), b = *(const u32x4*)(ob + o_);
                        const f32x4 v0 = acc[ai][bj][m][0], v1 = acc[ai][bj][m][1];
                        const float y0 = (bflo(a.x) + bflo(b.x)) * rstd * g0[0] * siluf_(v0[0]), y1 = (bfhi(a.x) + bfhi(b.x)) * rstd * g0[1] * siluf_(v0[1]);
                        const float y2 = (bflo(a.y) + bflo(b.y)) * rstd * g0[2] * siluf_(v0[2]), y3 = (bfhi(a.y) + bfhi(b.y)) * rstd * g0[3] * siluf_(v0[3]);
                        const float y4 = (bflo(a.z) + bflo(b.z)) * rstd * g1[0] * siluf_(v1[0]), y5 = (bfhi(a.z) + bfhi(b.z)) * rstd * g1[1] * siluf_(v1[1]);
                        const float y6 = (bflo(a.w) + bflo(b.w)) * rstd * g1[2] * siluf_(v1[2]), y7 = (bfhi(a.w) + bfhi(b.w)) * rstd * g1[3] * siluf_(v1[3]);
                        u32x4 w; w.x = cvt_pk_bf16(y0, y1); w.y = cvt_pk_bf16(y2, y3); w.z = cvt_pk_bf16(y4, y5); w.w = cvt_pk_bf16(y6, y7);
                        *(u32x4*)(dst + off + bj * 128) = w; } }
            return;
        }
        const bf16_t* src = (const bf16_t*)(ws + WS_Q);
#pragma unroll
        for (int ai = 0; ai < 2; ++ai)
#pragma unroll
            for (int m = 0; m < 4; ++m) { const size_t ioff = (size_t)(row0 + ai * 128 + m * 16) * 1024 + cg0, off = (size_t)(row0 + ai * 128 + m * 16) * dp + cg0;
#pragma unroll
                for (int bj = 0; bj < 2; ++bj) { f32x4 v0 = acc[ai][bj][m][0], v1 = acc[ai][bj][m][1];
                    if (grp == 0) { const u32x4 s = *(const u32x4*)(src + ioff + bj * 128);
                        v0[0] = siluf_(v0[0]) * bflo(s.x); v0[1] = siluf_(v0[1]) * bfhi(s.x); v0[2] = siluf_(v0[2]) * bflo(s.y); v0[3] = siluf_(v0[3]) * bfhi(s.y);
                        v1[0] = siluf_(v1[0]) * bflo(s.z); v1[1] = siluf_(v1[1]) * bfhi(s.z); v1[2] = siluf_(v1[2]) * bflo(s.w); v1[3] = siluf_(v1[3]) * bfhi(s.w);
                    } else {
#pragma unroll
                        for (int e = 0; e < 4; ++e) { v0[e] = sigmoidf_(v0[e]); v1[e] = sigmoidf_(v1[e]); }
                    }
                    u32x4 w; w.x = cvt_pk_bf16(v0[0], v0[1]); w.y = cvt_pk_bf16(v0[2], v0[3]); w.z = cvt_pk_bf16(v1[0], v1[1]); w.w = cvt_pk_bf16(v1[2], v1[3]);
                    *(u32x4*)(dst + off + bj * 128) = w; } }
    }
};
struct SchedOne {
    int pm, pn; const char* H; const char* W;
    __device__ __forceinline__ bool next(int i, pg8::Unit& u) const {
        if (i > 1) return false;
        u.pm = pm; u.pn = pn + i; u.kind = 0; u.A = H + (size_t)pm * (256 * 1024 * 2); u.B = W + (size_t)(pn + i) * (256 * 1024 * 2); return true;
    }
};
struct SchedM {
    int G, c; const char* Y; const char* WB;
    __device__ __forceinline__ bool next(int i, pg8::Unit& u) const {
        const int tile = i * G + c; if (tile >= 128 * 4) return false;
        pg8::tile_map(tile, 128, 4, u.pm, u.pn); u.kind = 0;
        u.A = Y + (size_t)u.pm * (256 * 2048 * 2); u.B = WB + (size_t)u.pn * (256 * 2048 * 2); return true;
    }
};
struct EpiM {
    static constexpr bool PERM = true, MID = true;
    unsigned char* ws; unsigned char* outb;
    __device__ __forceinline__ void mid(f32x4 (&acc)[2][2][4][2], const pg8::Unit& u, int wr, int wc, int fr, int fq) const {
        const size_t ubo = ((size_t)(u.pm * 256 + wr * 64) * 1024 + u.pn * 256 + wc * 32) * 2; unsigned loff = (unsigned)(fr * 1024 + 8 * fq) * 2u;
        asm volatile("" : "+v"(loff));
        const unsigned char* ga = outb + OUT_GA + ubo; const unsigned char* gh = ws + WS_GH + ubo;
#pragma unroll
        for (int ai = 0; ai < 2; ++ai)
#pragma unroll
            for (int m = 0; m < 4; ++m) { const unsigned char* gar = ga + (size_t)((ai * 128 + m * 16) * 2048); const unsigned char* ghr = gh + (size_t)((ai * 128 + m * 16) * 2048);
#pragma unroll
                for (int bj = 0; bj < 2; ++bj) { const u32x4 a = *(const u32x4*)(gar + bj * 256 + loff), h = *(const u32x4*)(ghr + bj * 256 + loff);
                    f32x4& v0 = acc[ai][bj][m][0]; f32x4& v1 = acc[ai][bj][m][1];
                    v0[0] *= bflo(a.x) * __builtin_amdgcn_rcpf(bflo(h.x)); v0[1] *= bfhi(a.x) * __builtin_amdgcn_rcpf(bfhi(h.x)); v0[2] *= bflo(a.y) * __builtin_amdgcn_rcpf(bflo(h.y)); v0[3] *= bfhi(a.y) * __builtin_amdgcn_rcpf(bfhi(h.y));
                    v1[0] *= bflo(a.z) * __builtin_amdgcn_rcpf(bflo(h.z)); v1[1] *= bfhi(a.z) * __builtin_amdgcn_rcpf(bfhi(h.z)); v1[2] *= bflo(a.w) * __builtin_amdgcn_rcpf(bflo(h.w)); v1[3] *= bfhi(a.w) * __builtin_amdgcn_rcpf(bfhi(h.w)); }
                asm volatile("" ::: "memory"); }
    }
    __device__ __forceinline__ void operator()(const f32x4 (&acc)[2][2][4][2], const pg8::Unit& u, int wr, int wc, int fr, int fq) const {
        const size_t ubo = ((size_t)(u.pm * 256 + wr * 64) * 1024 + u.pn * 256 + wc * 32) * 2; unsigned loff = (unsigned)(fr * 1024 + 8 * fq) * 2u;
        asm volatile("" : "+v"(loff));
        const unsigned char* gate = ws + WS_GH + ubo; unsigned char* mm = ws + WS_MM + ubo;
#pragma unroll
        for (int ai = 0; ai < 2; ++ai)
#pragma unroll
            for (int m = 0; m < 4; ++m) { const unsigned char* gr = gate + (size_t)((ai * 128 + m * 16) * 2048); unsigned char* mr = mm + (size_t)((ai * 128 + m * 16) * 2048);
#pragma unroll
                for (int bj = 0; bj < 2; ++bj) { f32x4 v0 = acc[ai][bj][m][0], v1 = acc[ai][bj][m][1]; const u32x4 g = *(const u32x4*)(gr + bj * 256 + loff);
                    v0[0] *= bflo(g.x); v0[1] *= bfhi(g.x); v0[2] *= bflo(g.y); v0[3] *= bfhi(g.y); v1[0] *= bflo(g.z); v1[1] *= bfhi(g.z); v1[2] *= bflo(g.w); v1[3] *= bfhi(g.w);
                    u32x4 w; w.x = cvt_pk_bf16(v0[0], v0[1]); w.y = cvt_pk_bf16(v0[2], v0[3]); w.z = cvt_pk_bf16(v1[0], v1[1]); w.w = cvt_pk_bf16(v1[2], v1[3]);
                    *(u32x4*)(mr + bj * 256 + loff) = w; } }
    }
};
struct SchedO {
    int G, c; const char* MMp; const char* W;
    __device__ __forceinline__ bool next(int i, pg8::Unit& u) const {
        const int L = i * G + c; if (L >= 128 * 4) return false;
        pg8::tile_map(L, 128, 4, u.pm, u.pn); u.kind = 0; u.A = MMp + (size_t)u.pm * (256 * 1024 * 2); u.B = W + (size_t)u.pn * (256 * 1024 * 2); return true;
    }
};
struct EpiOut {
    static constexpr bool PERM = false, MID = false;
    const float* x; float* out; const float* par;
    __device__ __forceinline__ void operator()(const f32x4 (&acc)[2][2][4][2], const pg8::Unit& u, int wr, int wc, int fr, int fq) const {
        const int row0 = u.pm * 256 + wr * 64 + fr, col0 = u.pn * 256 + wc * 32 + 4 * fq;
        const float* gp = par + PAR_MOD + (u.pm >> 4) * 3072 + 2048 + col0;
        f32x4 gv[2][2];
#pragma unroll
        for (int bj = 0; bj < 2; ++bj)
#pragma unroll
            for (int n = 0; n < 2; ++n) gv[bj][n] = *(const f32x4*)(gp + bj * 128 + n * 16);
#pragma unroll
        for (int ai = 0; ai < 2; ++ai)
#pragma unroll
            for (int m = 0; m < 4; ++m) { const size_t off = (size_t)(row0 + ai * 128 + m * 16) * 1024 + col0;
#pragma unroll
                for (int bj = 0; bj < 2; ++bj)
#pragma unroll
                    for (int n = 0; n < 2; ++n) { const f32x4 xv = *(const f32x4*)(x + off + bj * 128 + n * 16); *(f32x4*)(out + off + bj * 128 + n * 16) = xv + gv[bj][n] * acc[ai][bj][m][n]; } }
    }
};

constexpr int CW_QUEUE = 8192;
__device__ __forceinline__ void mix_phase(Frame& F, volatile LAS unsigned* MISC) {
    const float lam = F.par[PAR_SCAL], shift2 = F.par[PAR_SCAL + 1];
    const int x = (F.G == 256) ? (F.vcu >> 5) : 0, nq = (F.G == 256) ? 8 : 1;
    unsigned* ctr = (unsigned*)(F.ws + WS_CTL) + CW_QUEUE + 64 * x;
    const int n_h = 128 / nq, n_a = 2048 / nq, n_g = 256 / nq;
    for (;;) {
        if (F.tid == 0) MISC[16] = __hip_atomic_fetch_add(ctr, 1u, __ATOMIC_RELAXED, __HIP_MEMORY_SCOPE_AGENT);
        __syncthreads();
        const int item = __builtin_amdgcn_readfirstlane((int)MISC[16]);
        __syncthreads();
        if (item >= n_h + n_a + n_g) break;
        if (item < n_h) { const int u = item * nq + x;
#if defined(REP_HG)
            hg::hgrn_unit<REP_HG - 1>(u >> 4, (u >> 1) & 7, u & 1, F.ws, F.lds, (unsigned short*)(F.outb + OUT_YH));
#endif
            hg::hgrn_unit<0>(u >> 4, (u >> 1) & 7, u & 1, F.ws, F.lds, nullptr); }
        else if (item >= n_h + n_a) { const int gi = (item - n_h - n_a) * nq + x;
            SchedOne Sc{gi >> 1, 8 + 2 * (gi & 1), (const char*)(F.outb + OUT_H), (const char*)(F.ws + WS_WIN + (size_t)7168 * 1024 * 2)};
            EpiZ E{F.ws, F.in[IN_HG], F.lds, F.outb};
            pg8::gemm_phase<EpiZ, SchedOne, true, true>(F.lds, D, Sc, E); }
        else { const int a = item - n_h, bh = (a >> 5) * nq + x, qb = a & 31, b = bh >> 3, h = bh & 7;
            const size_t qoff = ((size_t)b * T + (size_t)qb * 128) * 1024 + h * 128;
            const bf16_t* Qb = (const bf16_t*)(F.ws + WS_Q) + qoff; bf16_t* Ob = (bf16_t*)(F.ws + WS_Q) + qoff;
            const bf16_t* Kh = (const bf16_t*)(F.ws + WS_KALL) + (size_t)bh * S * 128;
            const bf16_t* Vh = (const bf16_t*)(F.ws + WS_VALL) + (size_t)bh * S * 128;
#if defined(REP_ATT)
            attn::attn_unit<REP_ATT - 1>(Qb, (bf16_t*)(F.outb + OUT_YH) + qoff, Kh, Vh, lam, shift2, F.in[IN_SUBG], (char*)F.ldsg, F.lds);
#endif
            attn::attn_unit<0>(Qb, Ob, Kh, Vh, lam, shift2, F.in[IN_SUBG], (char*)F.ldsg, F.lds); }
    }
}

constexpr int N_PHASES = 9;
__global__ void __launch_bounds__(512, 2) mega_fwd(Args args) {
    extern __shared__ __attribute__((aligned(16))) unsigned char lds[];
    Frame F;
    F.lds = (LAS unsigned char*)lds; F.ldsg = lds;
    F.tid = threadIdx.x; F.lane = F.tid & 63; F.wave = __builtin_amdgcn_readfirstlane(F.tid >> 6);
    F.G = gridDim.x; { const int bx = blockIdx.x; F.vcu = (F.G % 8 == 0) ? (bx % 8) * (F.G / 8) + bx / 8 : bx; }
#pragma unroll
    for (int i = 0; i < 21; ++i) F.in[i] = args.in[i];
    F.ws = args.ws; F.outb = (unsigned char*)args.out; F.par = (float*)(args.ws + WS_PAR);
    volatile LAS unsigned* MISC = (volatile LAS unsigned*)(F.lds + MISC_OFF);
    for (int u = F.tid; u < (LDS_BYTES - LDSCTL_OFF) / 4; u += 512) ((LAS unsigned*)(F.lds + LDSCTL_OFF))[u] = 0u;
    __syncthreads();
    XcdBarrier bar; bar.bar = (unsigned*)(args.ws + WS_CTL) + CW_BAR; bar.x = 0; bar.st = nullptr;
    if (MK_ONE_LAUNCH) bar = xcd_barrier_post((unsigned*)(args.ws + WS_CTL) + CW_BAR, MISC + 8);
    const int lo = args.ph_lo, hi = args.ph_hi;
#ifndef REPEAT_MASK
#define REPEAT_MASK 0
#endif
#ifndef PH_MASK
#define PH_MASK 0x1ff
#endif
#define IN(k) (((PH_MASK >> (k)) & 1) && lo <= (k) && (k) < hi)
#define REP(k) (((REPEAT_MASK >> (k)) & 1) ? 2 : 1)
#define SEAM(k) do { if (IN(k) && IN((k) + 1)) xcd_barrier(bar); } while (0)
    if (IN(0)) for (int rep_ = 0; rep_ < REP(0); ++rep_) { p0a(F); __syncthreads(); } SEAM(0);
    if (IN(1)) for (int rep_ = 0; rep_ < REP(1); ++rep_) { p0b(F); p0_weights(F); __syncthreads(); } SEAM(1);
#if defined(REP_P1)
    if (IN(2)) { SchedIn Sc{F.G, (int)blockIdx.x, (const char*)(F.outb + OUT_H), (const char*)(F.ws + WS_HC), (const char*)(F.ws + WS_WIN)};
        EpiProbe<REP_P1> E{F.outb + OUT_YH};
        pg8::gemm_phase<EpiProbe<REP_P1>, SchedIn, true, true>(F.lds, D, Sc, E); }
#endif
    if (IN(2)) for (int rep_ = 0; rep_ < REP(2); ++rep_) {
        SchedIn Sc{F.G, (int)blockIdx.x, (const char*)(F.outb + OUT_H), (const char*)(F.ws + WS_HC), (const char*)(F.ws + WS_WIN)};
        EpiIn E{F.ws, F.par, F.in[IN_KG], F.in[IN_QG]};
        pg8::gemm_phase<EpiIn, SchedIn, true, true>(F.lds, D, Sc, E);
    } SEAM(2);
    if (IN(4)) { mix_phase(F, MISC); } SEAM(4);
    if (IN(6)) for (int rep_ = 0; rep_ < REP(6); ++rep_) {
        SchedZ Sc{F.G, (int)blockIdx.x, (const char*)(F.outb + OUT_H), (const char*)(F.ws + WS_WIN + (size_t)7168 * 1024 * 2)};
        EpiZ E{F.ws, F.in[IN_HG], F.lds, F.outb};
        pg8::gemm_phase<EpiZ, SchedZ, true, true>(F.lds, D, Sc, E);
    } SEAM(6);
    if (IN(7)) for (int rep_ = 0; rep_ < REP(7); ++rep_) {
        SchedM Sc{F.G, (int)blockIdx.x, (const char*)(F.ws + WS_YA), (const char*)(F.ws + WS_WBA)};
        EpiM E{F.ws, F.outb};
        pg8::gemm_phase<EpiM, SchedM, true, true>(F.lds, 2 * D, Sc, E);
    } SEAM(7);
    if (IN(8)) for (int rep_ = 0; rep_ < REP(8); ++rep_) {
        SchedO Sc{F.G, (int)blockIdx.x, (const char*)(F.ws + WS_MM), (const char*)(F.ws + WS_WO)};
        EpiOut E{F.in[IN_X], args.out, F.par};
        pg8::gemm_phase<EpiOut, SchedO, true, true>(F.lds, D, Sc, E);
    }
#undef IN
#undef SEAM
}

extern "C" void kernel_launch(void* const* d_in, const int* in_sizes, int n_in, void* d_out, int out_size, void* d_ws, size_t ws_size, hipStream_t stream) {
    static int grid = 0;
    if (grid == 0) {
        if (n_in != 21 || in_sizes[0] != M * D || out_size != M * D || ws_size < WS_END) { fprintf(stderr, "kernel_launch: unexpected shapes: n_in %d in0 %d out %d ws %zu (need %zu)\n", n_in, n_in > 0 ? in_sizes[0] : -1, out_size, ws_size, (size_t)WS_END); grid = -1; return; }
        int dev = 0, cus = 0, per_cu = 0;
        if (hipGetDevice(&dev) != hipSuccess || hipDeviceGetAttribute(&cus, hipDeviceAttributeMultiprocessorCount, dev) != hipSuccess) { grid = -1; return; }
        if (hipFuncSetAttribute((const void*)mega_fwd, hipFuncAttributeMaxDynamicSharedMemorySize, LDS_BYTES) != hipSuccess) { fprintf(stderr, "kernel_launch: hipFuncSetAttribute failed\n"); grid = -1; return; }
        if (hipOccupancyMaxActiveBlocksPerMultiprocessor(&per_cu, (const void*)mega_fwd, 512, LDS_BYTES) != hipSuccess || per_cu < 1) fprintf(stderr, "kernel_launch: occupancy query reports %d\n", per_cu);
        (void)hipGetLastError();
        grid = cus;
        if (grid != 256) fprintf(stderr, "kernel_launch: %d CUs; this build assumes 256\n", grid);
    }
    if (grid < 0) return;
    (void)hipMemsetAsync((char*)d_ws + WS_CTL, 0, CTL_ZERO_BYTES, stream);
    Args a{};
    for (int i = 0; i < 21; ++i) a.in[i] = (const float*)d_in[i];
    a.out = (float*)d_out; a.ws = (unsigned char*)d_ws;
    if (MK_ONE_LAUNCH) { a.ph_lo = 0; a.ph_hi = N_PHASES; hipLaunchKernelGGL(mega_fwd, dim3(grid), dim3(512), LDS_BYTES, stream, a); }
    else for (int p = 0; p < N_PHASES; ++p) { a.ph_lo = p; a.ph_hi = p + 1; hipLaunchKernelGGL(mega_fwd, dim3(grid), dim3(512), LDS_BYTES, stream, a); }
    const hipError_t le = hipPeekAtLastError();
    if (le != hipSuccess) fprintf(stderr, "kernel_launch: launch failed: %s\n", hipGetErrorName(le));
}
```

Measured before the change: 2.156 ms.

## Replace global phase barriers with per-XCD local barriers and relocate workspace panels

When the grid is evenly spread across eight XCDs, later phase seams switch from a grid-wide barrier to per-XCD local barriers. Work is remapped so each XCD owns one batch, and intermediate Y/MM panels move into per-batch slots inside the KV workspace. The change also retunes GEMM grouping and wait counts, moves weight prep to the first phase, shrinks the control memset, uses rsq intrinsics, and simplifies the attention epilogue export. The aim is less global synchronisation and better locality, at the cost of complex ordering assumptions that could race if the batch-to-XCD mapping fails.

After: 2.083 ms, median of 3. -3.4%, faster.

```diff
diff --git a/kernel.hip b/kernel.hip
--- a/kernel.hip
+++ b/kernel.hip
@@ -26,7 +26,7 @@
 typedef GAS unsigned gu32;
 
 constexpr size_t MiB = 1u << 20;
-constexpr size_t WS_CTL = 0, CTL_ZERO_BYTES = 1 * MiB;
+constexpr size_t WS_CTL = 0, CTL_ZERO_BYTES = 64 * 1024;
 constexpr size_t WS_PAR = 1 * MiB;
 constexpr size_t WS_WIN = 2 * MiB;
 constexpr size_t WS_WBA = 24 * MiB, WS_WBH = 26 * MiB, WS_WO = 28 * MiB;
@@ -35,6 +35,9 @@
 constexpr size_t WS_Q = 374 * MiB, WS_QH = 438 * MiB;
 constexpr size_t WS_END = 502 * MiB;
 constexpr size_t WS_YA = 34 * MiB, WS_YHH = 98 * MiB, WS_GA = 162 * MiB, WS_GH = 438 * MiB, WS_MM = 290 * MiB;
+constexpr size_t BATCH_KV_BYTES = (size_t)NH * S * 128 * 2;
+__host__ __device__ __forceinline__ size_t ya_panel_off(int pm) { const int b = pm >> 4, p = pm & 15; return (p < 8 ? WS_KALL : WS_VALL) + (size_t)b * BATCH_KV_BYTES + (size_t)(p & 7) * MiB; }
+__host__ __device__ __forceinline__ size_t mm_panel_off(int pm) { const int b = pm >> 4, p = pm & 15; return WS_IALL + (size_t)b * BATCH_KV_BYTES + (size_t)p * (512 * 1024); }
 constexpr size_t OUT_H = 0, OUT_YH = 64 * MiB, OUT_GA = 64 * MiB;
 constexpr int PAR_MOD = 0;
 constexpr int PAR_LBF = 9 * 3072, PAR_LBB = PAR_LBF + 1024;
@@ -54,7 +57,9 @@
 __device__ __forceinline__ float bf2f(unsigned short b) { return __builtin_bit_cast(float, (unsigned)b << 16); }
 __device__ __forceinline__ float bflo(unsigned w) { return __builtin_bit_cast(float, w << 16); }
 __device__ __forceinline__ float bfhi(unsigned w) { return __builtin_bit_cast(float, w & 0xffff0000u); }
+typedef float f32x2_t_ __attribute__((ext_vector_type(2))); typedef __bf16 bf16x2_t_ __attribute__((ext_vector_type(2)));
 __device__ __forceinline__ unsigned cvt_pk_bf16(float lo, float hi) { unsigned r; asm volatile("v_cvt_pk_bf16_f32 %0, %1, %2" : "=v"(r) : "v"(lo), "v"(hi)); return r; }
+__device__ __forceinline__ unsigned cvt_pk_bf16_t(float lo, float hi) { const f32x2_t_ v = {lo, hi}; const bf16x2_t_ b = __builtin_convertvector(v, bf16x2_t_); return __builtin_bit_cast(unsigned, b); }
 __device__ __forceinline__ unsigned pk_f16(float lo, float hi) { _Float16 a = (_Float16)lo, b = (_Float16)hi; return (unsigned)__builtin_bit_cast(unsigned short, a) | ((unsigned)__builtin_bit_cast(unsigned short, b) << 16); }
 __device__ __forceinline__ float f16lo(unsigned w) { return (float)__builtin_bit_cast(_Float16, (unsigned short)(w & 0xffffu)); }
 __device__ __forceinline__ float f16hi(unsigned w) { return (float)__builtin_bit_cast(_Float16, (unsigned short)(w >> 16)); }
@@ -67,7 +72,7 @@
 }
 
 namespace pg8 {
-constexpr int BM = 256, BK = 64, HALF = 128, HTB = HALF * BK * 2, STAGE_BYTES = 8 * HTB, NXCD = 8, WGM = 2;
+constexpr int BM = 256, BK = 64, HALF = 128, HTB = HALF * BK * 2, STAGE_BYTES = 8 * HTB, NXCD = 8, WGM = 4;
 __host__ __device__ __forceinline__ int lds_byte(int r, int c) { const int st = (r >> 4) * 2 + (c >> 5), rr = r & 15, cc = c & 31, ob = rr * 64 + cc * 2; return st * 1024 + (ob ^ (((ob >> 9) & 1) << 5)); }
 __host__ __device__ __forceinline__ void stage_rc(int b, int& R, int& C) { const int st = b / 1024, sb = b % 1024, swz = sb ^ (((sb >> 9) & 1) << 5); R = (st >> 1) * 16 + swz / 64; C = (st & 1) * 32 + (swz % 64) / 2; }
 __host__ __device__ __forceinline__ int perm32(int rho) { const int n = rho >> 4, i = rho & 15; return 8 * (i >> 2) + 4 * n + (i & 3); }
@@ -124,7 +129,7 @@
         if (wr == 1) PG8_BAR;
         PG8_WAIT_V(2); PG8_BAR;
         PG8_STAGE(PG8_SB(1, 0), cB + kstep, voffB); PG8_STAGE(PG8_SA(1, 0), cA + kstep, voffA); PG8_STAGE(PG8_SB(1, 1), cB + hstep + kstep, voffB);
-        PG8_WAIT_V(6); PG8_BAR;
+        PG8_WAIT_V(0); PG8_BAR;
     } else {
         PG8_STAGE(PG8_SB(0, 0), cB, voffB); PG8_STAGE(PG8_SA(0, 0), cA, voffA); PG8_STAGE(PG8_SB(0, 1), cB + hstep, voffB); PG8_STAGE(PG8_SA(0, 1), cA + hstep, voffA);
         if (wr == 1) PG8_BAR;
@@ -142,10 +147,11 @@
             const char* a2 = last ? nA : cA + (size_t)(t + 2) * kstep; const char* b2 = last ? nB : cB + (size_t)(t + 2) * kstep;
             const char* a3 = a2 + kstep; const char* b3 = b2 + kstep;
             if constexpr (SP2) {
+#define PG8_WAIT_V12() do { if constexpr (Epi::STORES16) asm volatile("s_cmp_eq_u32 %0, 0\n\ts_cbranch_scc1 1f\n\ts_waitcnt vmcnt(8)\n1:\n\ts_waitcnt vmcnt(24)" :: "s"(t) : "memory", "scc"); else PG8_WAIT_V(8); } while (0)
             PG8_LDB(B0, 0, 0); PG8_LDB(B1, 0, 1); PG8_SCHED; PG8_LDA(At, 0, 0); PG8_STAGE(PG8_SA(1, 1), a1 + hstep, voffA);
-            PG8_WAIT_V(8); PG8_WAIT_L(0); PG8_BAR; PG8_MMA(0, 0, At, B0); PG8_MMA(0, 1, At, B1); PG8_BAR; PG8_SCHED;
+            PG8_WAIT_V12(); PG8_WAIT_L(0); PG8_BAR; PG8_MMA(0, 0, At, B0); PG8_MMA(0, 1, At, B1); PG8_BAR; PG8_SCHED;
             PG8_LDA(At, 0, 1); PG8_STAGE(PG8_SB(0, 0), b2, voffB); PG8_STAGE(PG8_SB(0, 1), b2 + hstep, voffB); PG8_STAGE(PG8_SA(0, 0), a2, voffA);
-            PG8_WAIT_V(8); PG8_WAIT_L(0); PG8_BAR; PG8_MMA(1, 0, At, B0); PG8_MMA(1, 1, At, B1); PG8_BAR; PG8_SCHED;
+            PG8_WAIT_V12(); PG8_WAIT_L(0); PG8_BAR; PG8_MMA(1, 0, At, B0); PG8_MMA(1, 1, At, B1); PG8_BAR; PG8_SCHED;
             PG8_LDB(B0, 1, 0); PG8_LDB(B1, 1, 1); PG8_SCHED; PG8_LDA(At, 1, 0); PG8_STAGE(PG8_SA(0, 1), a2 + hstep, voffA);
             PG8_WAIT_V(8); PG8_WAIT_L(0); PG8_BAR; PG8_MMA(0, 0, At, B0); PG8_MMA(0, 1, At, B1); PG8_BAR; PG8_SCHED;
             PG8_LDA(At, 1, 1); PG8_STAGE(PG8_SB(1, 0), b3, voffB); PG8_STAGE(PG8_SB(1, 1), b3 + hstep, voffB); PG8_STAGE(PG8_SA(1, 0), a3, voffA);
@@ -193,6 +199,7 @@
 #undef PG8_LDB
 #undef PG8_MMA
 #undef PG8_WAIT_V
+#undef PG8_WAIT_V12
 #undef PG8_WAIT_L
 #undef PG8_BAR
 #undef PG8_SCHED
@@ -215,16 +222,17 @@
 struct XcdBarrier { unsigned* bar; unsigned x; volatile LAS unsigned* st; };
 __device__ __forceinline__ XcdBarrier xcd_barrier_post(unsigned* bar, volatile LAS unsigned* st) {
     XcdBarrier b; b.bar = bar; b.x = xb_xcc_id(); b.st = st;
-    if (threadIdx.x == 0) (void)xb_add(&bar[XB_XCNT(b.x)], 1u);
+    if (threadIdx.x == 0) st[2] = xb_add(&bar[XB_XCNT(b.x)], 1u);
     return b;
 }
-__device__ __forceinline__ void xcd_barrier_complete(unsigned* bar, unsigned x, unsigned& nloc, unsigned& nx) {
+__device__ __forceinline__ void xcd_barrier_complete(unsigned* bar, unsigned x, unsigned& nloc, unsigned& nx, unsigned& even8) {
     const unsigned G = gridDim.x * gridDim.y * gridDim.z;
-    unsigned sum, cnt, mine, sp = 0u;
+    unsigned sum, cnt, mine, full, sp = 0u;
     for (;;) {
-        sum = 0u; cnt = 0u; mine = 0u;
-#pragma unroll
-        for (unsigned j = 0; j < 16; ++j) { const unsigned c = xb_ld(&bar[XB_XCNT(j)]); sum += c; cnt += (c > 0u) ? 1u : 0u; mine = (j == x) ? c : mine; }
+        sum = 0u; cnt = 0u; mine = 0u; full = 0u;
+#pragma unroll
+        for (unsigned j = 0; j < 16; ++j) { const unsigned c = xb_ld(&bar[XB_XCNT(j)]); sum += c; cnt += (c > 0u) ? 1u : 0u; mine = (j == x) ? c : mine; full += (j < 8u && c == 32u) ? 1u : 0u; }
+        even8 = (sum == G && G == 256u && full == 8u) ? 1u : 0u;
         if (sum == G) break;
         __builtin_amdgcn_s_sleep(1);
         if ((++sp & 255u) == 0u) { if (xb_ld(&bar[XB_TMO])) break; if (sp > XB_SPIN_CAP) { atomicAdd(&bar[XB_TMO], 1u); break; } }
@@ -238,7 +246,7 @@
         unsigned* bar = b.bar;
         __builtin_amdgcn_s_waitcnt(0);
         unsigned nloc = b.st[0], nx = b.st[1];
-        if (nloc == 0u) { xcd_barrier_complete(bar, b.x, nloc, nx); b.st[0] = nloc; b.st[1] = nx; }
+        if (nloc == 0u) { unsigned e8; xcd_barrier_complete(bar, b.x, nloc, nx, e8); b.st[0] = nloc; b.st[1] = nx; b.st[3] = e8; }
         const unsigned old = xb_add(&bar[XB_XSUB(b.x)], 1u);
         const unsigned gen = old / nloc;
         if (old + 1u == (gen + 1u) * nloc) {
@@ -260,10 +268,30 @@
     __syncthreads();
 }
 
+template <bool PAIRS = false>
+__device__ __forceinline__ void xcd_local_barrier(const XcdBarrier& b, const unsigned p0 = 0u, const unsigned p1 = 0u) {
+    asm volatile("s_waitcnt vmcnt(0)" ::: "memory");
+    __syncthreads();
+    if (threadIdx.x == 0) {
+        unsigned* bar = b.bar;
+        __builtin_amdgcn_s_waitcnt(0);
+        const unsigned nloc = b.st[0];
+        const unsigned old = xb_add(&bar[XB_XSUB(b.x)], 1u);
+        const unsigned gen = old / nloc;
+        if (old + 1u == (gen + 1u) * nloc) xb_add(&bar[XB_XGEN(b.x)], 1u);
+        else XB_SPIN(xb_ld(&bar[XB_XGEN(b.x)]) == gen, bar);
+        if constexpr (PAIRS) { XB_SPIN(xb_ld(&bar[XB_XGEN(p0)]) <= gen, bar); XB_SPIN(xb_ld(&bar[XB_XGEN(p1)]) <= gen, bar); }
+        __builtin_amdgcn_fence(__ATOMIC_ACQUIRE, "agent");
+        asm volatile("s_waitcnt vmcnt(0)" ::: "memory");
+    }
+    __syncthreads();
+}
+
 struct Args { const float* in[21]; float* out; unsigned char* ws; int ph_lo, ph_hi; };
 struct Frame {
     LAS unsigned char* lds; unsigned char* ldsg;
     int tid, lane, wave, vcu, G;
+    int cidx, xq, xl;
     const float* in[21]; unsigned char* ws; unsigned char* outb; float* par;
 };
 enum { IN_X = 0, IN_C, IN_CTX, IN_CCTX, IN_WMOD, IN_BMOD, IN_NG, IN_WIN, IN_QG, IN_KG, IN_LQ1, IN_LK1, IN_LQ2, IN_LK2, IN_SUBG, IN_LBF, IN_LBB, IN_HG, IN_WBA, IN_WBH, IN_WO };
@@ -289,7 +317,7 @@
 __device__ __forceinline__ void p0_weights(Frame& F) {
     {
         LAS float* scr = (LAS float*)(F.lds + F.wave * 16384);
-        const int gw = F.vcu * 8 + F.wave, NGW = F.G * 8;
+        const int bx = (int)blockIdx.x, nbusy = F.G > 97 ? 97 : 0, gw = (bx >= nbusy ? (bx - nbusy) : (F.G - nbusy) + bx) * 8 + F.wave, NGW = F.G * 8;
         constexpr int I_IN = (D / 64) * (NIN / 32), I_SQ = (D / 64) * (D / 32);
         constexpr int NITEMS = I_IN + 3 * I_SQ;
         for (int it = gw; it < NITEMS; it += NGW) {
@@ -353,8 +381,11 @@
 __device__ __forceinline__ void p0b(Frame& F) {
     const int gw = F.vcu * 8 + F.wave, NGW = F.G * 8;
     const GAS f32x4* gn = (const GAS f32x4*)F.in[IN_NG] + F.lane;
-    for (int m0 = gw; m0 < M + MC; m0 += 2 * NGW) {
-        f32x4 v[2][4]; float rstd[2]; const int mm[2] = {m0, m0 + NGW};
+    const int nrows = F.xl ? 17 : (M + MC - gw + NGW - 1) / NGW, lw = (F.cidx >> 3) * 8 + F.wave;
+#define P0B_ROW(i) (F.xl ? ((lw + 256 * (i)) < T ? F.xq * T + lw + 256 * (i) : M + F.xq * LC + (lw + 256 * (i) - T)) : gw + NGW * (i))
+    for (int i0 = 0; i0 < nrows; i0 += 2) {
+        const int m0 = P0B_ROW(i0);
+        f32x4 v[2][4]; float rstd[2]; const int mm[2] = {m0, (i0 + 1 < nrows) ? P0B_ROW(i0 + 1) : M + MC};
 #pragma unroll
         for (int q = 0; q < 2; ++q) { const int m = mm[q] < M + MC ? mm[q] : m0; const float* xrow = (m < M) ? F.in[IN_X] + (size_t)m * D : F.in[IN_CTX] + (size_t)(m - M) * D;
             const GAS f32x4* xr = (const GAS f32x4*)xrow + F.lane;
@@ -364,7 +395,7 @@
         for (int q = 0; q < 2; ++q) { float s = 0.f;
 #pragma unroll
             for (int j = 0; j < 4; ++j) s += (v[q][j].x * v[q][j].x + v[q][j].y * v[q][j].y) + (v[q][j].z * v[q][j].z + v[q][j].w * v[q][j].w);
-            rstd[q] = 1.f / sqrtf(wave_sum(s) * (1.f / D) + EPS); }
+            rstd[q] = __builtin_amdgcn_rsqf(wave_sum(s) * (1.f / D) + EPS); }
 #pragma unroll
         for (int q = 0; q < 2; ++q) { const int m = mm[q]; if (m >= M + MC) break;
             const bool lat = m < M; const int mr = lat ? (m >> 12) : 8;
@@ -377,6 +408,7 @@
                 const f32x4 h = v[q][j] * rstd[q] * g * (a + 1.f) + b;
                 u32x2 w; w.x = pk2(h.x, h.y); w.y = pk2(h.z, h.w); o8[64 * j] = w; } }
     }
+#undef P0B_ROW
 }
 
 struct SchedIn {
@@ -390,7 +422,7 @@
     }
 };
 template <int MODE> struct EpiProbe {
-    static constexpr bool PERM = true, MID = false;
+    static constexpr bool PERM = true, MID = false, STORES16 = false;
     unsigned char* scratch;
     __device__ __forceinline__ void operator()(const f32x4 (&acc)[2][2][4][2], const pg8::Unit& u, int wr, int wc, int fr, int fq) const {
         if constexpr (MODE == 3) {
@@ -413,7 +445,7 @@
     }
 };
 struct EpiIn {
-    static constexpr bool PERM = true, MID = false;
+    static constexpr bool PERM = true, MID = false, STORES16 = true;
     unsigned char* ws; const float* par; const float* kgain; const float* qgain;
     __device__ __forceinline__ void qk_epi(const f32x4 (&acc)[2][2][4][2], const pg8::Unit& u, int wr, int wc, int fr, int fq, const bool isq) const {
         const int head = (u.pn & 3) * 2 + (wc >> 1), map = wc & 1;
@@ -434,7 +466,7 @@
 #pragma unroll
                     for (int n = 0; n < 2; ++n) { const f32x4 x = acc[ai][bj][m][n]; ss += (x[0] * x[0] + x[1] * x[1]) + (x[2] * x[2] + x[3] * x[3]); }
                 ss += __shfl_xor(ss, 16); ss += __shfl_xor(ss, 32);
-                const float rstd = gs / sqrtf(ss * (1.f / 64.f) + EPS);
+                const float rstd = gs * __builtin_amdgcn_rsqf(ss * (1.f / 64.f) + EPS);
                 const int tpos = (u.pm & 15) * 256 + lr;
                 unsigned char* rowp = ub + (size_t)((ai * 128 + m * 16) * rs * 2) + loff;
 #pragma unroll
@@ -551,6 +583,8 @@
     v_reads<3>(fb, vb); pv_mma(o[2], fa, pa0, pa1, pa2, pa3);
     pv_mma(o[3], fb, pa0, pa1, pa2, pa3);
 }
+__device__ __forceinline__ void glds16s(const void* gbase, unsigned voff, unsigned lds_dst) { unsigned keep;
+    asm volatile("s_mov_b32 %0, m0\n\ts_mov_b32 m0, %3\n\ts_nop 0\n\tglobal_load_lds_dwordx4 %1, %2\n\ts_mov_b32 m0, %0" : "=&s"(keep) : "v"(voff), "s"(gbase), "s"(lds_dst) : "memory"); }
 __device__ __forceinline__ void glds16(const void* gsrc, unsigned lds_dst) { unsigned keep;
     asm volatile("s_mov_b32 %0, m0\n\ts_mov_b32 m0, %2\n\ts_nop 0\n\tglobal_load_lds_dwordx4 %1, off\n\ts_mov_b32 m0, %0" : "=&s"(keep) : "v"(gsrc), "s"(lds_dst) : "memory"); }
 template <int ABL>
@@ -578,8 +612,8 @@
     const unsigned ldsw = (unsigned)wid * 2048u, lds0 = (unsigned)(uintptr_t)lds;
 #define DMA(t) do { if constexpr (ABL & 8) break; const char* vt_ = (const char*)Vh + (size_t)(t) * (KVBLK * LDK * 2); const char* kt_ = (const char*)Kh + (size_t)(t) * (KVBLK * LDK * 2); const unsigned so_ = (unsigned)((t) & 3) * SLOT + ldsw; \
     _Pragma("unroll") for (int i_ = 0; i_ < 2; ++i_) { \
-        glds16(vt_ + vsrc[i_], (unsigned)__builtin_amdgcn_readfirstlane((int)(lds0 + so_ + i_ * 1024))); \
-        glds16(kt_ + ksrc[i_], (unsigned)__builtin_amdgcn_readfirstlane((int)(lds0 + so_ + SHM_V + i_ * 1024))); } } while (0)
+        glds16s(vt_, vsrc[i_], (unsigned)__builtin_amdgcn_readfirstlane((int)(lds0 + so_ + i_ * 1024))); \
+        glds16s(kt_, ksrc[i_], (unsigned)__builtin_amdgcn_readfirstlane((int)(lds0 + so_ + SHM_V + i_ * 1024))); } } while (0)
 #define WAITBAR(N) asm volatile("s_waitcnt vmcnt(" #N ") lgkmcnt(0)\n\ts_barrier" ::: "memory")
     f32x16 pA0, pA1, pB0, pB1; bf16x8 pa0, pa1, pa2, pa3; constexpr int NT = S / KVBLK;
 #define SL(t) (((t) & 3) * SLOT)
@@ -619,6 +653,9 @@
 #undef WAITBAR
     { auto rr = __builtin_amdgcn_permlane32_swap(__float_as_uint(l_reg), __float_as_uint(l_reg), false, false); l_reg = __uint_as_float(rr[0]) + __uint_as_float(rr[1]); }
     const int lane_e = (int)__builtin_amdgcn_mbcnt_hi(~0u, __builtin_amdgcn_mbcnt_lo(~0u, 0u)), r32e = lane_e & 31, hie = lane_e >> 5;
+    float sg[4];
+#pragma unroll
+    for (int d0 = 0; d0 < 4; ++d0) sg[d0] = subg[32 * d0 + r32e] * (1.f - LAM_INIT);
     float* wsf = (float*)(lds + XS_OFF) + wid * 64;
     if (hie == 0) wsf[r32e] = l_reg;
     asm volatile("s_waitcnt lgkmcnt(0)" ::: "memory");
@@ -627,31 +664,24 @@
     for (int r = 0; r < 16; ++r) rli[r] = __builtin_amdgcn_rcpf(wsf[crow(r, hie)]);
     __syncthreads();
     float* exch = (float*)lds + (size_t)wq * 4096 + lane_e;
-    if (map == 1) {
-#pragma unroll
-        for (int r = 0; r < 16; ++r) { const float sc2 = lam * rli[r];
-#pragma unroll
-            for (int d0 = 0; d0 < 4; ++d0) exch[(r * 4 + d0) * 64] = o[d0][r] * sc2; }
-    }
+#define EXPORT_ROWS(R0, SCALE) do { _Pragma("unroll") for (int r = (R0); r < (R0) + 8; ++r) { const float sc2 = (SCALE) * rli[r]; \
+        _Pragma("unroll") for (int d0 = 0; d0 < 4; ++d0) exch[(r * 4 + d0) * 64] = o[d0][r] * sc2; } } while (0)
+    if (map == 0) EXPORT_ROWS(8, 1.f); else EXPORT_ROWS(0, lam);
+#undef EXPORT_ROWS
     __syncthreads();
-    if (map == 0) {
-        float sg[4];
-#pragma unroll
-        for (int d0 = 0; d0 < 4; ++d0) sg[d0] = subg[32 * d0 + r32e] * (1.f - LAM_INIT);
-#pragma unroll
-        for (int r = 0; r < 16; ++r) {
-            float v[4]; float ss = 0.f;
-#pragma unroll
-            for (int d0 = 0; d0 < 4; ++d0) { v[d0] = o[d0][r] * rli[r] - exch[(r * 4 + d0) * 64]; ss += v[d0] * v[d0]; }
-            ss += __shfl_xor(ss, 1); ss += __shfl_xor(ss, 2); ss += __shfl_xor(ss, 4); ss += __shfl_xor(ss, 8); ss += __shfl_xor(ss, 16);
-            const float rstd = 1.f / sqrtf(ss * (1.f / 128.f) + EPS);
-            bf16_t* srow = (bf16_t*)(lds + 65536 + wq * 8704 + crow(r, hie) * 272) + r32e;
-#pragma unroll
-            for (int d0 = 0; d0 < 4; ++d0) srow[32 * d0] = (bf16_t)f2bf(v[d0] * rstd * sg[d0]);
-        }
+    {
+#define FINISH_ROWS(R0, OWN, SGN) do { _Pragma("unroll") for (int r = (R0); r < (R0) + 8; ++r) { \
+            float v[4]; float ss = 0.f; const float own = (OWN) * rli[r]; \
+            _Pragma("unroll") for (int d0 = 0; d0 < 4; ++d0) { v[d0] = (SGN) * (o[d0][r] * own - exch[(r * 4 + d0) * 64]); ss += v[d0] * v[d0]; } \
+            ss += __shfl_xor(ss, 1); ss += __shfl_xor(ss, 2); ss += __shfl_xor(ss, 4); ss += __shfl_xor(ss, 8); ss += __shfl_xor(ss, 16); \
+            const float rstd = __builtin_amdgcn_rsqf(ss * (1.f / 128.f) + EPS); \
+            bf16_t* srow = (bf16_t*)(lds + 65536 + wq * 8704 + crow(r, hie) * 272) + r32e; \
+            _Pragma("unroll") for (int d0 = 0; d0 < 4; ++d0) srow[32 * d0] = (bf16_t)f2bf(v[d0] * rstd * sg[d0]); } } while (0)
+        if (map == 0) FINISH_ROWS(0, 1.f, 1.f); else FINISH_ROWS(8, lam, -1.f);
+#undef FINISH_ROWS
         asm volatile("s_waitcnt lgkmcnt(0)" ::: "memory");
 #pragma unroll
-        for (int i = 0; i < 8; ++i) { const int row = 4 * i + (lane_e >> 4), ch = lane_e & 15;
+        for (int i = 0; i < 4; ++i) { const int row = 16 * map + 4 * i + (lane_e >> 4), ch = lane_e & 15;
             const u32x4 val = *(const u32x4*)(lds + 65536 + wq * 8704 + row * 272 + ch * 16);
             *(u32x4*)(Ob + (size_t)(wq * 32 + row) * 1024 + ch * 8) = val; }
     }
@@ -701,34 +731,38 @@
             const float p2 = __builtin_bit_cast(float, __builtin_amdgcn_mov_dpp(__builtin_bit_cast(int, s2), 0x44, 0xf, 0xf, false));
             inc[e] = (lg >= 2) ? s2 + p2 : s2; ex[e] = inc[e] - s; } }
 }
-__device__ __forceinline__ void hg_e1(const HgG& R, LAS unsigned char* lds, const int w, const int oc, const int lg) {
-    float inc[8], ex[8]; hg_prefix(R, inc, ex, lg);
+__device__ __forceinline__ void hg_e1(const HgG& R, float (&ex)[8], LAS unsigned char* lds, const int w, const int oc, const int lg) {
+    float inc[8]; hg_prefix(R, inc, ex, lg);
     if (lg == 3) { *(LAS f32x4*)(lds + OFF_TOT + (w * 128 + 8 * oc) * 4) = (f32x4){inc[0], inc[1], inc[2], inc[3]}; *(LAS f32x4*)(lds + OFF_TOT + (w * 128 + 8 * oc + 4) * 4) = (f32x4){inc[4], inc[5], inc[6], inc[7]}; }
 }
-__device__ __forceinline__ void hg_e2(const HgG& R, LAS unsigned char* lds, const int tid, const int w, const int oc, const int lg, const int t0) {
-    float inc[8], ex[8]; hg_prefix(R, inc, ex, lg);
+__device__ __forceinline__ void hg_e2(const HgG& R, const float (&ex)[8], LAS unsigned char* lds, const int tid, const int w, const int oc, const int lg, const int t0) {
+    float my_off0 = 0.f, my_off1 = 0.f, my_bm0 = 0.f, my_bm1 = 0.f;
+    { float cum0 = 0.f, cum1 = 0.f;
+#pragma unroll
+      for (int k = 0; k < 8; ++k) { const f32x2 t = *(const LAS f32x2*)(lds + OFF_TOT + (k * 128 + 8 * oc + 2 * lg) * 4);
+          if (k == w) { my_off0 = cum0; my_off1 = cum1; } cum0 += t.x; cum1 += t.y; if (k == 3) { my_bm0 = cum0; my_bm1 = cum1; } }
+      if (w == 0) {
+          *(LAS f32x2*)(lds + OFF_C1 + (8 * oc + 2 * lg) * 4) = (f32x2){__builtin_amdgcn_exp2f(my_bm0 * LOG2E), __builtin_amdgcn_exp2f(my_bm1 * LOG2E)};
+          *(LAS f32x2*)(lds + OFF_C2 + (8 * oc + 2 * lg) * 4) = (f32x2){__builtin_amdgcn_exp2f((cum0 - my_bm0) * LOG2E), __builtin_amdgcn_exp2f((cum1 - my_bm1) * LOG2E)};
+          *(LAS f32x2*)(lds + OFF_D + (8 * oc + 2 * lg) * 4) = (f32x2){__builtin_amdgcn_exp2f(cum0 * LOG2E), __builtin_amdgcn_exp2f(cum1 * LOG2E)}; } }
+#define HG_QB(v, ep) __builtin_bit_cast(float, __builtin_amdgcn_mov_dpp(__builtin_bit_cast(int, v), (ep) * 0x55, 0xf, 0xf, false))
     const u32x4 qa = *(const LAS u32x4*)(lds + OFF_QST + tid * 32), qb = *(const LAS u32x4*)(lds + OFF_QST + tid * 32 + 16);
     u32x4 oq0, oq1, ok0, ok1;
-#pragma unroll
-    for (int ep = 0; ep < 4; ++ep) {
-        float cum0 = 0.f, cum1 = 0.f, off0 = 0.f, off1 = 0.f, bm0 = 0.f, bm1 = 0.f;
-#pragma unroll
-        for (int k = 0; k < 8; ++k) { const f32x2 t = *(const LAS f32x2*)(lds + OFF_TOT + (k * 128 + 8 * oc + 2 * ep) * 4);
-            if (k == w) { off0 = cum0; off1 = cum1; } cum0 += t.x; cum1 += t.y; if (k == 3) { bm0 = cum0; bm1 = cum1; } }
-        const float xa0 = f16lo(R.ga[ep]), xa1 = f16hi(R.ga[ep]), xb0 = f16lo(R.gb[ep]), xb1 = f16hi(R.gb[ep]);
-        const float ba0 = off0 + ex[2 * ep] + xa0, ba1 = off1 + ex[2 * ep + 1] + xa1, bb0 = ba0 + xb0, bb1 = ba1 + xb1;
-        const float eaa0 = __builtin_amdgcn_exp2f(fminf(ba0 - bm0, 80.f) * LOG2E), eaa1 = __builtin_amdgcn_exp2f(fminf(ba1 - bm1, 80.f) * LOG2E);
-        const float eab0 = __builtin_amdgcn_exp2f(fminf(bb0 - bm0, 80.f) * LOG2E), eab1 = __builtin_amdgcn_exp2f(fminf(bb1 - bm1, 80.f) * LOG2E);
-        const float eba0 = __builtin_amdgcn_exp2f(fminf(bm0 - ba0, 80.f) * LOG2E), eba1 = __builtin_amdgcn_exp2f(fminf(bm1 - ba1, 80.f) * LOG2E);
-        const float ebb0 = __builtin_amdgcn_exp2f(fminf(bm0 - bb0, 80.f) * LOG2E), ebb1 = __builtin_amdgcn_exp2f(fminf(bm1 - bb1, 80.f) * LOG2E);
-        const float ka0 = 1.f - __builtin_amdgcn_exp2f(xa0 * LOG2E), ka1 = 1.f - __builtin_amdgcn_exp2f(xa1 * LOG2E), kb0 = 1.f - __builtin_amdgcn_exp2f(xb0 * LOG2E), kb1 = 1.f - __builtin_amdgcn_exp2f(xb1 * LOG2E);
-        oq0[ep] = cvt_pk_bf16(bflo(qa[ep]) * eaa0, bfhi(qa[ep]) * eaa1); oq1[ep] = cvt_pk_bf16(bflo(qb[ep]) * eab0, bfhi(qb[ep]) * eab1);
-        ok0[ep] = cvt_pk_bf16(ka0 * eba0, ka1 * eba1); ok1[ep] = cvt_pk_bf16(kb0 * ebb0, kb1 * ebb1);
-        if (w == 0 && lg == 0) {
-            *(LAS f32x2*)(lds + OFF_C1 + (8 * oc + 2 * ep) * 4) = (f32x2){__builtin_amdgcn_exp2f(bm0 * LOG2E), __builtin_amdgcn_exp2f(bm1 * LOG2E)};
-            *(LAS f32x2*)(lds + OFF_C2 + (8 * oc + 2 * ep) * 4) = (f32x2){__builtin_amdgcn_exp2f((cum0 - bm0) * LOG2E), __builtin_amdgcn_exp2f((cum1 - bm1) * LOG2E)};
-            *(LAS f32x2*)(lds + OFF_D + (8 * oc + 2 * ep) * 4) = (f32x2){__builtin_amdgcn_exp2f(cum0 * LOG2E), __builtin_amdgcn_exp2f(cum1 * LOG2E)}; }
-        __builtin_amdgcn_sched_barrier(0); }
+#define HG_E2_EP(ep) do { \
+        const float off0 = HG_QB(my_off0, ep), off1 = HG_QB(my_off1, ep), bm0 = HG_QB(my_bm0, ep), bm1 = HG_QB(my_bm1, ep); \
+        const float xa0 = f16lo(R.ga[ep]), xa1 = f16hi(R.ga[ep]), xb0 = f16lo(R.gb[ep]), xb1 = f16hi(R.gb[ep]); \
+        const float ba0 = off0 + ex[2 * ep] + xa0, ba1 = off1 + ex[2 * ep + 1] + xa1, bb0 = ba0 + xb0, bb1 = ba1 + xb1; \
+        const float eaa0 = __builtin_amdgcn_exp2f(fminf(ba0 - bm0, 80.f) * LOG2E), eaa1 = __builtin_amdgcn_exp2f(fminf(ba1 - bm1, 80.f) * LOG2E); \
+        const float eab0 = __builtin_amdgcn_exp2f(fminf(bb0 - bm0, 80.f) * LOG2E), eab1 = __builtin_amdgcn_exp2f(fminf(bb1 - bm1, 80.f) * LOG2E); \
+        const float eba0 = __builtin_amdgcn_exp2f(fminf(bm0 - ba0, 80.f) * LOG2E), eba1 = __builtin_amdgcn_exp2f(fminf(bm1 - ba1, 80.f) * LOG2E); \
+        const float ebb0 = __builtin_amdgcn_exp2f(fminf(bm0 - bb0, 80.f) * LOG2E), ebb1 = __builtin_amdgcn_exp2f(fminf(bm1 - bb1, 80.f) * LOG2E); \
+        const float ka0 = 1.f - __builtin_amdgcn_exp2f(xa0 * LOG2E), ka1 = 1.f - __builtin_amdgcn_exp2f(xa1 * LOG2E), kb0 = 1.f - __builtin_amdgcn_exp2f(xb0 * LOG2E), kb1 = 1.f - __builtin_amdgcn_exp2f(xb1 * LOG2E); \
+        oq0[ep] = cvt_pk_bf16(bflo(qa[ep]) * eaa0, bfhi(qa[ep]) * eaa1); oq1[ep] = cvt_pk_bf16(bflo(qb[ep]) * eab0, bfhi(qb[ep]) * eab1); \
+        ok0[ep] = cvt_pk_bf16(ka0 * eba0, ka1 * eba1); ok1[ep] = cvt_pk_bf16(kb0 * ebb0, kb1 * ebb1); \
+        __builtin_amdgcn_sched_barrier(0); } while (0)
+    HG_E2_EP(0); HG_E2_EP(1); HG_E2_EP(2); HG_E2_EP(3);
+#undef HG_E2_EP
+#undef HG_QB
     const int pt0 = prow(t0);
     *(LAS u32x4*)(lds + OFF_QT + t0 * QPITCH + 16 * oc) = oq0; *(LAS u32x4*)(lds + OFF_QT + (t0 + 1) * QPITCH + 16 * oc) = oq1;
     *(LAS u32x4*)(lds + OFF_KT + pt0 * PITCH + 16 * oc) = ok0; *(LAS u32x4*)(lds + OFF_KT + (pt0 + 1) * PITCH + 16 * oc) = ok1;
@@ -747,7 +781,8 @@
     int l15 = lane & 15, g = lane >> 4, q4 = l15 >> 2, p4 = lane & 3, oc = lane >> 2, lg = lane & 3, t0 = 2 * (4 * w + lg), tid = w * 64 + lane;
     HgRegs RN;
     if (c + 2 < S / 64) hg_prefetch<ABL>(RN, c + 2, dir, t0, oc, G, I, QH);
-    if (more) hg_e1(R, lds, w, oc, lg);
+    float ex[8];
+    if (more && w < 4) hg_e1(R, ex, lds, w, oc, lg);
     f32x4 o[4];
     const int trb = ((g >> 1) * 16 + (g & 1) * 4 + q4) * PITCH;
     if (lat) {
@@ -795,11 +830,11 @@
         St[blk] = dd * St[blk] + cc * tt;
         if (blk == 3) __builtin_amdgcn_sched_barrier(0);
     }
+    if (more && w >= 4) hg_e1(R, ex, lds, w, oc, lg);
     asm volatile("s_waitcnt lgkmcnt(0)\n\ts_barrier" : "+v"(St[0]), "+v"(St[1]), "+v"(St[2]), "+v"(St[3]), "+v"(St[4]), "+v"(St[5]), "+v"(St[6]), "+v"(St[7]) :: "memory");
     lane = lane_in; asm volatile("" : "+v"(lane));
     l15 = lane & 15; g = lane >> 4; q4 = l15 >> 2; p4 = lane & 3; oc = lane >> 2; lg = lane & 3; t0 = 2 * (4 * w + lg); tid = w * 64 + lane;
     const int vrow = tid >> 3, vpc = tid & 7;
-    if (more) hg_e2(R, lds, tid, w, oc, lg, t0);
     if (lat) {
         bf16x8 af[6];
         af[0] = *(const LAS bf16x8*)(lds + OFF_ASC + (l15) * APITCH + (8 * g) * 2); af[1] = *(const LAS bf16x8*)(lds + OFF_ASC + (16 + l15) * APITCH + (8 * g) * 2);
@@ -808,6 +843,10 @@
         o[0] = __builtin_amdgcn_mfma_f32_16x16x32_bf16(af[0], vf[0], o[0], 0, 0, 0); o[1] = __builtin_amdgcn_mfma_f32_16x16x32_bf16(af[1], vf[0], o[1], 0, 0, 0);
         o[2] = __builtin_amdgcn_mfma_f32_16x16x32_bf16(af[2], vf[0], o[2], 0, 0, 0); o[3] = __builtin_amdgcn_mfma_f32_16x16x32_bf16(af[4], vf[0], o[3], 0, 0, 0);
         o[2] = __builtin_amdgcn_mfma_f32_16x16x32_bf16(af[3], vf[1], o[2], 0, 0, 0); o[3] = __builtin_amdgcn_mfma_f32_16x16x32_bf16(af[5], vf[1], o[3], 0, 0, 0);
+        __builtin_amdgcn_sched_barrier(0);
+    }
+    if (more) hg_e2(R, ex, lds, tid, w, oc, lg, t0);
+    if (lat) {
 #pragma unroll
         for (int ti = 0; ti < 4; ++ti)
 #pragma unroll
@@ -836,7 +875,7 @@
     __syncthreads();
     HgG R;
     hg_stash(RA, R, 0, lds, tid, oc, t0);
-    hg_e1(R, lds, w, oc, lg); HG_BAR(); hg_e2(R, lds, tid, w, oc, lg, t0); HG_BAR();
+    { float ex0[8]; hg_e1(R, ex0, lds, w, oc, lg); HG_BAR(); hg_e2(R, ex0, lds, tid, w, oc, lg, t0); HG_BAR(); }
     hg_stash(RB, R, 1, lds, tid, oc, t0);
 #pragma unroll 1
     for (int c = 0; c < S / 64; ++c) hg_chunk<ABL>(c, R, St, b, h, dir, G, I, QH, scratch, lds, w, lane);
@@ -855,12 +894,12 @@
     }
 };
 struct EpiZ {
-    static constexpr bool PERM = true, MID = false;
+    static constexpr bool PERM = true, MID = false, STORES16 = true;
     unsigned char* ws; const float* hgain; LAS unsigned char* lds; unsigned char* outb;
     __device__ __forceinline__ void operator()(const f32x4 (&acc)[2][2][4][2], const pg8::Unit& u, int wr, int wc, int fr, int fq) const {
         const int grp = u.pn >> 2, cg0 = (u.pn & 3) * 256 + wc * 32 + 8 * fq;
-        bf16_t* dst = (grp == 2 ? (bf16_t*)(outb + OUT_GA) : (bf16_t*)(ws + (grp < 2 ? WS_YA : WS_GH))) + (grp == 1 ? 1024 : 0); const int dp = grp < 2 ? 2048 : 1024;
-        const int row0 = u.pm * 256 + wr * 64 + fr;
+        bf16_t* dst = (grp == 2 ? (bf16_t*)(outb + OUT_GA) : (bf16_t*)(ws + (grp < 2 ? ya_panel_off(u.pm) : WS_GH))) + (grp == 1 ? 1024 : 0); const int dp = grp < 2 ? 2048 : 1024;
+        const int row0 = u.pm * 256 + wr * 64 + fr, drow0 = grp < 2 ? wr * 64 + fr : row0;
         if (grp == 1) {
             const size_t hb = ((size_t)((u.pm >> 4) * NH + (u.pn & 3) * 2) * S + LC + (u.pm & 15) * 256 + wr * 64 + fr) * 128 + wc * 32 + 8 * fq;
             const bf16_t* of = (const bf16_t*)(ws + WS_GF) + hb; const bf16_t* ob = (const bf16_t*)(ws + WS_GB) + hb;
@@ -881,11 +920,11 @@
 #pragma unroll
             for (int ai = 0; ai < 2; ++ai)
 #pragma unroll
-                for (int m = 0; m < 4; ++m) { const size_t off = (size_t)(row0 + ai * 128 + m * 16) * dp + cg0;
+                for (int m = 0; m < 4; ++m) { const size_t off = (size_t)(drow0 + ai * 128 + m * 16) * dp + cg0;
 #pragma unroll
                     for (int bj = 0; bj < 2; ++bj) { const size_t o_ = (size_t)(ai * 128 + m * 16) * 128 + (size_t)bj * S * 128;
                         const f32x4 p = *(const LAS f32x4*)(xs + ((ai * 128 + wr * 64 + m * 16 + fr) * 2 + bj) * 4);
-                        const float rstd = 1.f / sqrtf(((p[0] + p[1]) + (p[2] + p[3])) * (1.f / 128.f) + EPS);
+                        const float rstd = __builtin_amdgcn_rsqf(((p[0] + p[1]) + (p[2] + p[3])) * (1.f / 128.f) + EPS);
                         const u32x4 a = *(const u32x4*)(of + o_), b = *(const u32x4*)(ob + o_);
                         const f32x4 v0 = acc[ai][bj][m][0], v1 = acc[ai][bj][m][1];
                         const float y0 = (bflo(a.x) + bflo(b.x)) * rstd * g0[0] * siluf_(v0[0]), y1 = (bfhi(a.x) + bfhi(b.x)) * rstd * g0[1] * siluf_(v0[1]);
@@ -900,7 +939,7 @@
 #pragma unroll
         for (int ai = 0; ai < 2; ++ai)
 #pragma unroll
-            for (int m = 0; m < 4; ++m) { const size_t ioff = (size_t)(row0 + ai * 128 + m * 16) * 1024 + cg0, off = (size_t)(row0 + ai * 128 + m * 16) * dp + cg0;
+            for (int m = 0; m < 4; ++m) { const size_t ioff = (size_t)(row0 + ai * 128 + m * 16) * 1024 + cg0, off = (size_t)(drow0 + ai * 128 + m * 16) * dp + cg0;
 #pragma unroll
                 for (int bj = 0; bj < 2; ++bj) { f32x4 v0 = acc[ai][bj][m][0], v1 = acc[ai][bj][m][1];
                     if (grp == 0) { const u32x4 s = *(const u32x4*)(src + ioff + bj * 128);
@@ -910,14 +949,14 @@
 #pragma unroll
                         for (int e = 0; e < 4; ++e) { v0[e] = sigmoidf_(v0[e]); v1[e] = sigmoidf_(v1[e]); }
                     }
-                    u32x4 w; w.x = cvt_pk_bf16(v0[0], v0[1]); w.y = cvt_pk_bf16(v0[2], v0[3]); w.z = cvt_pk_bf16(v1[0], v1[1]); w.w = cvt_pk_bf16(v1[2], v1[3]);
+                    u32x4 w; w.x = cvt_pk_bf16_t(v0[0], v0[1]); w.y = cvt_pk_bf16_t(v0[2], v0[3]); w.z = cvt_pk_bf16_t(v1[0], v1[1]); w.w = cvt_pk_bf16_t(v1[2], v1[3]);
                     *(u32x4*)(dst + off + bj * 128) = w; } }
     }
 };
 struct SchedOne {
     int pm, pn; const char* H; const char* W;
     __device__ __forceinline__ bool next(int i, pg8::Unit& u) const {
-        if (i > 1) return false;
+        if (i > 0) return false;
         u.pm = pm; u.pn = pn + i; u.kind = 0; u.A = H + (size_t)pm * (256 * 1024 * 2); u.B = W + (size_t)(pn + i) * (256 * 1024 * 2); return true;
     }
 };
@@ -926,11 +965,11 @@
     __device__ __forceinline__ bool next(int i, pg8::Unit& u) const {
         const int tile = i * G + c; if (tile >= 128 * 4) return false;
         pg8::tile_map(tile, 128, 4, u.pm, u.pn); u.kind = 0;
-        u.A = Y + (size_t)u.pm * (256 * 2048 * 2); u.B = WB + (size_t)u.pn * (256 * 2048 * 2); return true;
+        u.A = Y + ya_panel_off(u.pm); u.B = WB + (size_t)u.pn * (256 * 2048 * 2); return true;
     }
 };
 struct EpiM {
-    static constexpr bool PERM = true, MID = true;
+    static constexpr bool PERM = true, MID = true, STORES16 = true;
     unsigned char* ws; unsigned char* outb;
     __device__ __forceinline__ void mid(f32x4 (&acc)[2][2][4][2], const pg8::Unit& u, int wr, int wc, int fr, int fq) const {
         const size_t ubo = ((size_t)(u.pm * 256 + wr * 64) * 1024 + u.pn * 256 + wc * 32) * 2; unsigned loff = (unsigned)(fr * 1024 + 8 * fq) * 2u;
@@ -945,12 +984,12 @@
                     f32x4& v0 = acc[ai][bj][m][0]; f32x4& v1 = acc[ai][bj][m][1];
                     v0[0] *= bflo(a.x) * __builtin_amdgcn_rcpf(bflo(h.x)); v0[1] *= bfhi(a.x) * __builtin_amdgcn_rcpf(bfhi(h.x)); v0[2] *= bflo(a.y) * __builtin_amdgcn_rcpf(bflo(h.y)); v0[3] *= bfhi(a.y) * __builtin_amdgcn_rcpf(bfhi(h.y));
                     v1[0] *= bflo(a.z) * __builtin_amdgcn_rcpf(bflo(h.z)); v1[1] *= bfhi(a.z) * __builtin_amdgcn_rcpf(bfhi(h.z)); v1[2] *= bflo(a.w) * __builtin_amdgcn_rcpf(bflo(h.w)); v1[3] *= bfhi(a.w) * __builtin_amdgcn_rcpf(bfhi(h.w)); }
-                asm volatile("" ::: "memory"); }
+                if (m == 3) asm volatile("" ::: "memory"); }
     }
     __device__ __forceinline__ void operator()(const f32x4 (&acc)[2][2][4][2], const pg8::Unit& u, int wr, int wc, int fr, int fq) const {
         const size_t ubo = ((size_t)(u.pm * 256 + wr * 64) * 1024 + u.pn * 256 + wc * 32) * 2; unsigned loff = (unsigned)(fr * 1024 + 8 * fq) * 2u;
         asm volatile("" : "+v"(loff));
-        const unsigned char* gate = ws + WS_GH + ubo; unsigned char* mm = ws + WS_MM + ubo;
+        const unsigned char* gate = ws + WS_GH + ubo; unsigned char* mm = ws + mm_panel_off(u.pm) + ((size_t)(wr * 64) * 1024 + u.pn * 256 + wc * 32) * 2;
 #pragma unroll
         for (int ai = 0; ai < 2; ++ai)
 #pragma unroll
@@ -966,11 +1005,11 @@
     int G, c; const char* MMp; const char* W;
     __device__ __forceinline__ bool next(int i, pg8::Unit& u) const {
         const int L = i * G + c; if (L >= 128 * 4) return false;
-        pg8::tile_map(L, 128, 4, u.pm, u.pn); u.kind = 0; u.A = MMp + (size_t)u.pm * (256 * 1024 * 2); u.B = W + (size_t)u.pn * (256 * 1024 * 2); return true;
+        pg8::tile_map(L, 128, 4, u.pm, u.pn); u.kind = 0; u.A = MMp + mm_panel_off(u.pm); u.B = W + (size_t)u.pn * (256 * 1024 * 2); return true;
     }
 };
 struct EpiOut {
-    static constexpr bool PERM = false, MID = false;
+    static constexpr bool PERM = false, MID = false, STORES16 = true;
     const float* x; float* out; const float* par;
     __device__ __forceinline__ void operator()(const f32x4 (&acc)[2][2][4][2], const pg8::Unit& u, int wr, int wc, int fr, int fq) const {
         const int row0 = u.pm * 256 + wr * 64 + fr, col0 = u.pn * 256 + wc * 32 + 4 * fq;
@@ -994,25 +1033,25 @@
 constexpr int CW_QUEUE = 8192;
 __device__ __forceinline__ void mix_phase(Frame& F, volatile LAS unsigned* MISC) {
     const float lam = F.par[PAR_SCAL], shift2 = F.par[PAR_SCAL + 1];
-    const int x = (F.G == 256) ? (F.vcu >> 5) : 0, nq = (F.G == 256) ? 8 : 1;
+    const int x = F.xq, nq = (F.G == 256) ? 8 : 1;
     unsigned* ctr = (unsigned*)(F.ws + WS_CTL) + CW_QUEUE + 64 * x;
-    const int n_h = 128 / nq, n_a = 2048 / nq, n_g = 256 / nq;
+    const int n_h = 128 / nq, n_a = 2048 / nq, n_g = 512 / nq;
     for (;;) {
         if (F.tid == 0) MISC[16] = __hip_atomic_fetch_add(ctr, 1u, __ATOMIC_RELAXED, __HIP_MEMORY_SCOPE_AGENT);
         __syncthreads();
         const int item = __builtin_amdgcn_readfirstlane((int)MISC[16]);
         __syncthreads();
         if (item >= n_h + n_a + n_g) break;
-        if (item < n_h) { const int u = item * nq + x;
+        if (item < n_h) { const int u = x * n_h + item;
 #if defined(REP_HG)
             hg::hgrn_unit<REP_HG - 1>(u >> 4, (u >> 1) & 7, u & 1, F.ws, F.lds, (unsigned short*)(F.outb + OUT_YH));
 #endif
             hg::hgrn_unit<0>(u >> 4, (u >> 1) & 7, u & 1, F.ws, F.lds, nullptr); }
-        else if (item >= n_h + n_a) { const int gi = (item - n_h - n_a) * nq + x;
-            SchedOne Sc{gi >> 1, 8 + 2 * (gi & 1), (const char*)(F.outb + OUT_H), (const char*)(F.ws + WS_WIN + (size_t)7168 * 1024 * 2)};
+        else if (item >= n_h + n_a) { const int gi = x * n_g + (item - n_h - n_a);
+            SchedOne Sc{gi >> 2, 8 + (gi & 3), (const char*)(F.outb + OUT_H), (const char*)(F.ws + WS_WIN + (size_t)7168 * 1024 * 2)};
             EpiZ E{F.ws, F.in[IN_HG], F.lds, F.outb};
             pg8::gemm_phase<EpiZ, SchedOne, true, true>(F.lds, D, Sc, E); }
-        else { const int a = item - n_h, bh = (a >> 5) * nq + x, qb = a & 31, b = bh >> 3, h = bh & 7;
+        else { const int a = item - n_h, bh = x * (n_a >> 5) + (a >> 5), qb = a & 31, b = bh >> 3, h = bh & 7;
             const size_t qoff = ((size_t)b * T + (size_t)qb * 128) * 1024 + h * 128;
             const bf16_t* Qb = (const bf16_t*)(F.ws + WS_Q) + qoff; bf16_t* Ob = (bf16_t*)(F.ws + WS_Q) + qoff;
             const bf16_t* Kh = (const bf16_t*)(F.ws + WS_KALL) + (size_t)bh * S * 128;
@@ -1049,36 +1088,42 @@
 #define IN(k) (((PH_MASK >> (k)) & 1) && lo <= (k) && (k) < hi)
 #define REP(k) (((REPEAT_MASK >> (k)) & 1) ? 2 : 1)
 #define SEAM(k) do { if (IN(k) && IN((k) + 1)) xcd_barrier(bar); } while (0)
-    if (IN(0)) for (int rep_ = 0; rep_ < REP(0); ++rep_) { p0a(F); __syncthreads(); } SEAM(0);
-    if (IN(1)) for (int rep_ = 0; rep_ < REP(1); ++rep_) { p0b(F); p0_weights(F); __syncthreads(); } SEAM(1);
+#define SEAM_XCD(k) do { if (IN(k) && IN((k) + 1)) { if (F.xl) xcd_local_barrier(bar); else xcd_barrier(bar); } } while (0)
+    F.cidx = (int)blockIdx.x; F.xq = (F.G == 256) ? (F.vcu >> 5) : 0; F.xl = 0;
+    if (IN(0)) for (int rep_ = 0; rep_ < REP(0); ++rep_) { p0a(F); p0_weights(F); __syncthreads(); } SEAM(0);
+    if (MK_ONE_LAUNCH && IN(0) && IN(1)) { const unsigned e8 = MISC[11], rk = MISC[10];
+        if (e8 == 1u) { F.xl = 1; F.xq = (int)bar.x; F.cidx = (int)(rk * 8u + bar.x); } }
+    if (IN(1)) for (int rep_ = 0; rep_ < REP(1); ++rep_) { p0b(F); __syncthreads(); } SEAM_XCD(1);
 #if defined(REP_P1)
     if (IN(2)) { SchedIn Sc{F.G, (int)blockIdx.x, (const char*)(F.outb + OUT_H), (const char*)(F.ws + WS_HC), (const char*)(F.ws + WS_WIN)};
         EpiProbe<REP_P1> E{F.outb + OUT_YH};
         pg8::gemm_phase<EpiProbe<REP_P1>, SchedIn, true, true>(F.lds, D, Sc, E); }
 #endif
     if (IN(2)) for (int rep_ = 0; rep_ < REP(2); ++rep_) {
-        SchedIn Sc{F.G, (int)blockIdx.x, (const char*)(F.outb + OUT_H), (const char*)(F.ws + WS_HC), (const char*)(F.ws + WS_WIN)};
+        SchedIn Sc{F.G, F.cidx, (const char*)(F.outb + OUT_H), (const char*)(F.ws + WS_HC), (const char*)(F.ws + WS_WIN)};
         EpiIn E{F.ws, F.par, F.in[IN_KG], F.in[IN_QG]};
         pg8::gemm_phase<EpiIn, SchedIn, true, true>(F.lds, D, Sc, E);
-    } SEAM(2);
-    if (IN(4)) { mix_phase(F, MISC); } SEAM(4);
+    } SEAM_XCD(2);
+    if (IN(4)) { mix_phase(F, MISC); } SEAM_XCD(4);
     if (IN(6)) for (int rep_ = 0; rep_ < REP(6); ++rep_) {
-        SchedZ Sc{F.G, (int)blockIdx.x, (const char*)(F.outb + OUT_H), (const char*)(F.ws + WS_WIN + (size_t)7168 * 1024 * 2)};
+        SchedZ Sc{F.G, F.cidx, (const char*)(F.outb + OUT_H), (const char*)(F.ws + WS_WIN + (size_t)7168 * 1024 * 2)};
         EpiZ E{F.ws, F.in[IN_HG], F.lds, F.outb};
         pg8::gemm_phase<EpiZ, SchedZ, true, true>(F.lds, D, Sc, E);
-    } SEAM(6);
+    } SEAM_XCD(6);
     if (IN(7)) for (int rep_ = 0; rep_ < REP(7); ++rep_) {
-        SchedM Sc{F.G, (int)blockIdx.x, (const char*)(F.ws + WS_YA), (const char*)(F.ws + WS_WBA)};
+        SchedM Sc{F.G, F.cidx, (const char*)F.ws, (const char*)(F.ws + WS_WBA)};
         EpiM E{F.ws, F.outb};
         pg8::gemm_phase<EpiM, SchedM, true, true>(F.lds, 2 * D, Sc, E);
-    } SEAM(7);
+    }
+    if (IN(7) && IN(8)) { if (F.xl) { const unsigned p = (unsigned)((2 * F.xq) & 7); xcd_local_barrier<true>(bar, p, p + 1u); } else xcd_barrier(bar); }
     if (IN(8)) for (int rep_ = 0; rep_ < REP(8); ++rep_) {
-        SchedO Sc{F.G, (int)blockIdx.x, (const char*)(F.ws + WS_MM), (const char*)(F.ws + WS_WO)};
+        SchedO Sc{F.G, F.cidx, (const char*)F.ws, (const char*)(F.ws + WS_WO)};
         EpiOut E{F.in[IN_X], args.out, F.par};
         pg8::gemm_phase<EpiOut, SchedO, true, true>(F.lds, D, Sc, E);
     }
 #undef IN
 #undef SEAM
+#undef SEAM_XCD
 }
 
 extern "C" void kernel_launch(void* const* d_in, const int* in_sizes, int n_in, void* d_out, int out_size, void* d_ws, size_t ws_size, hipStream_t stream) {
```
